# Kernel optimization log

Hardware: AMD Instinct MI355X
Metric: run time of the kernel (lower is better)

## Reference

```python
"""Two-layer interleaved hybrid decoder trunk segment.

Layer i uses token mixer (i mod 2) alone:
  mixer 0: sliding-window (128) grouped-query softmax attention with learned per-head
           sinks and partial rotary (first quarter of each head dim, theta 5e5),
           computed over banded 128-query blocks.
  mixer 1: HGRN2 gated linear recurrence with state expansion (chunkwise form), forget
           gate lower-bounded by a learned per-layer bound that grows with layer index.
Each mixer is widened Mamba-block style: its single combined input projection also
produces a SiLU gate path (branch width) multiplying the branch output before the
output projection. No separate channel mixer. Sandwich RMSNorm around every sub-layer:
  x <- x + RMSNorm_post(mixer(RMSNorm_pre(x)))

Inputs:  x (BATCH, SEQ, D_MODEL) float32, positions (BATCH, SEQ) int32, parameters.
Output:  (BATCH, SEQ, D_MODEL).
"""
import jax, jax.numpy as jnp
from jax import lax

D_MODEL = 1024
BATCH = 32
SEQ = 2048
DEPTH = 2

N_MIXERS = 2
N_ATTN_LAYERS = (DEPTH + 1) // 2
N_REC_LAYERS = DEPTH // 2

HEAD_DIM = 64
N_HEADS = D_MODEL // HEAD_DIM
N_KV_HEADS = 2
GROUP = N_HEADS // N_KV_HEADS
ATTN_WIDTH = N_HEADS * HEAD_DIM
KV_WIDTH = N_KV_HEADS * HEAD_DIM
ATTN_IN = 2 * ATTN_WIDTH + 2 * KV_WIDTH
WINDOW = 128
ATTN_BLOCK = 128
ROPE_THETA = 500000.0
ROPE_DIM = HEAD_DIM // 4

REC_HEADS = 8
REC_KEY_DIM = 128
REC_VALUE_DIM = D_MODEL // REC_HEADS
FORGET_DIM = REC_HEADS * REC_KEY_DIM
REC_WIDTH = REC_HEADS * REC_VALUE_DIM
REC_IN = 2 * FORGET_DIM + 2 * REC_WIDTH
REC_CHUNK = 32

NORM_EPS = 1e-6


def rmsnorm(x, w):
    xf = x.astype(jnp.float32)
    y = xf * lax.rsqrt(jnp.mean(xf * xf, axis=-1, keepdims=True) + NORM_EPS)
    return (y * w.astype(jnp.float32)).astype(x.dtype)


def partial_rope(x, positions):
    half = ROPE_DIM // 2
    inv_freq = ROPE_THETA ** (-(jnp.arange(half, dtype=jnp.float32) * 2.0 / ROPE_DIM))
    ang = positions.astype(jnp.float32)[..., None] * inv_freq
    cos = jnp.cos(ang)[:, :, None, :]
    sin = jnp.sin(ang)[:, :, None, :]
    x1 = x[..., :half].astype(jnp.float32)
    x2 = x[..., half:ROPE_DIM].astype(jnp.float32)
    r1 = x1 * cos - x2 * sin
    r2 = x2 * cos + x1 * sin
    return jnp.concatenate([r1.astype(x.dtype), r2.astype(x.dtype), x[..., ROPE_DIM:]], axis=-1)


def sliding_window_gqa(q, k, v, sinks):
    B, T = q.shape[0], q.shape[1]
    nb = T // ATTN_BLOCK
    qb = q.reshape(B, nb, ATTN_BLOCK, N_KV_HEADS, GROUP, HEAD_DIM).transpose(1, 0, 2, 3, 4, 5)

    def span(t):
        tb = t.reshape(B, nb, ATTN_BLOCK, N_KV_HEADS, HEAD_DIM)
        prev = jnp.pad(tb, ((0, 0), (1, 0), (0, 0), (0, 0), (0, 0)))[:, :-1]
        return jnp.concatenate([prev, tb], axis=2).transpose(1, 0, 2, 3, 4)

    kk, vv = span(k), span(v)
    q_rel = jnp.arange(ATTN_BLOCK)[:, None] + ATTN_BLOCK
    k_rel = jnp.arange(2 * ATTN_BLOCK)[None, :]
    band = (k_rel <= q_rel) & (q_rel - k_rel < WINDOW)
    sink = sinks.astype(jnp.float32).reshape(N_KV_HEADS, GROUP)[None, :, :, None]
    scale = HEAD_DIM ** -0.5

    def block(args):
        qi, ki, vi, idx = args
        s = jnp.einsum('bqhgd,bkhd->bhgqk', qi, ki, preferred_element_type=jnp.float32) * scale
        valid = band & ((idx > 0) | (k_rel >= ATTN_BLOCK))
        s = jnp.where(valid, s, -jnp.inf)
        m = jnp.maximum(jnp.max(s, axis=-1), sink)
        p = jnp.exp(s - m[..., None])
        denom = jnp.sum(p, axis=-1) + jnp.exp(sink - m)
        p = (p / denom[..., None]).astype(vi.dtype)
        return jnp.einsum('bhgqk,bkhd->bqhgd', p, vi)

    out = lax.map(block, (qb, kk, vv, jnp.arange(nb)))
    return out.transpose(1, 0, 2, 3, 4, 5).reshape(B, T, ATTN_WIDTH)


def attention_mixer(h, positions, w_in, b_in, sinks, w_out, b_out):
    B, T = h.shape[0], h.shape[1]
    proj = h @ w_in + b_in
    q, k, v, z = jnp.split(proj, [ATTN_WIDTH, ATTN_WIDTH + KV_WIDTH, ATTN_WIDTH + 2 * KV_WIDTH], axis=-1)
    q = partial_rope(q.reshape(B, T, N_HEADS, HEAD_DIM), positions)
    k = partial_rope(k.reshape(B, T, N_KV_HEADS, HEAD_DIM), positions)
    v = v.reshape(B, T, N_KV_HEADS, HEAD_DIM)
    o = sliding_window_gqa(q, k, v, sinks)
    return (o * jax.nn.silu(z)) @ w_out + b_out


def chunked_gated_recurrence(q, k, v, log_f):
    B, T, H, K = q.shape
    V = v.shape[-1]
    nc = T // REC_CHUNK

    def to_chunks(t):
        return t.reshape(B, nc, REC_CHUNK, H, t.shape[-1]).transpose(1, 0, 3, 2, 4)

    qc, kc, vc, gc = to_chunks(q), to_chunks(k), to_chunks(v), to_chunks(log_f)
    causal = jnp.tril(jnp.ones((REC_CHUNK, REC_CHUNK), dtype=bool))[:, :, None]

    def step(S, inp):
        qi, ki, vi, gi = inp
        b = jnp.cumsum(gi, axis=2)
        b_last = b[:, :, -1:, :]
        o_inter = jnp.einsum('bhck,bhkv->bhcv', qi * jnp.exp(b), S)
        diff = b[:, :, :, None, :] - b[:, :, None, :, :]
        decay = jnp.exp(jnp.where(causal, diff, -jnp.inf))
        scores = jnp.einsum('bhtk,bhtsk->bhts', qi, decay * ki[:, :, None, :, :])
        o_intra = jnp.einsum('bhts,bhsv->bhtv', scores, vi)
        S_new = S * jnp.exp(b_last)[:, :, 0, :, None] + jnp.einsum(
            'bhck,bhcv->bhkv', ki * jnp.exp(b_last - b), vi)
        return S_new, o_inter + o_intra

    S0 = jnp.zeros((B, H, K, V), jnp.float32)
    _, o = lax.scan(step, S0, (qc, kc, vc, gc))
    return o.transpose(1, 0, 3, 2, 4).reshape(B, T, H, V)


def hgrn2_mixer(h, lower_bound, w_in, gnorm_w, w_out):
    B, T = h.shape[0], h.shape[1]
    proj = h @ w_in
    q, f, i, z = jnp.split(proj, [FORGET_DIM, 2 * FORGET_DIM, 2 * FORGET_DIM + REC_WIDTH], axis=-1)
    q = jax.nn.silu(q.astype(jnp.float32)).reshape(B, T, REC_HEADS, REC_KEY_DIM)
    lb = lower_bound.astype(jnp.float32)
    log_f = jnp.logaddexp(jnp.log(lb), jnp.log1p(-lb) + jax.nn.log_sigmoid(f.astype(jnp.float32)))
    k = -jnp.expm1(log_f)
    log_f = log_f.reshape(B, T, REC_HEADS, REC_KEY_DIM)
    k = k.reshape(B, T, REC_HEADS, REC_KEY_DIM)
    v = i.astype(jnp.float32).reshape(B, T, REC_HEADS, REC_VALUE_DIM)
    o = chunked_gated_recurrence(q, k, v, log_f)
    o = o * lax.rsqrt(jnp.mean(o * o, axis=-1, keepdims=True) + NORM_EPS) * gnorm_w.astype(jnp.float32)
    o = o.reshape(B, T, REC_WIDTH) * jax.nn.silu(z.astype(jnp.float32))
    return o.astype(h.dtype) @ w_out


def setup_inputs(seed: int = 0) -> dict:
    key = jax.random.key(seed)
    ks = jax.random.split(key, 16)
    f32 = jnp.float32
    x = jax.random.normal(ks[0], (BATCH, SEQ, D_MODEL), f32)
    offsets = jax.random.randint(ks[1], (BATCH, 1), 0, 4096, dtype=jnp.int32)
    positions = offsets + jnp.arange(SEQ, dtype=jnp.int32)[None, :]
    pre_norm_w = 1.0 + 0.02 * jax.random.normal(ks[2], (DEPTH, D_MODEL), f32)
    post_norm_w = 1.0 + 0.02 * jax.random.normal(ks[3], (DEPTH, D_MODEL), f32)
    attn_w_in = jax.random.normal(ks[4], (N_ATTN_LAYERS, D_MODEL, ATTN_IN), f32) * D_MODEL ** -0.5
    attn_b_in = 0.02 * jax.random.normal(ks[5], (N_ATTN_LAYERS, ATTN_IN), f32)
    attn_sinks = 0.5 * jax.random.normal(ks[6], (N_ATTN_LAYERS, N_HEADS), f32)
    attn_w_out = jax.random.normal(ks[7], (N_ATTN_LAYERS, ATTN_WIDTH, D_MODEL), f32) * ATTN_WIDTH ** -0.5
    attn_b_out = 0.02 * jax.random.normal(ks[8], (N_ATTN_LAYERS, D_MODEL), f32)
    rec_w_in = jax.random.normal(ks[9], (N_REC_LAYERS, D_MODEL, REC_IN), f32) * D_MODEL ** -0.5
    rec_lb_logits = 0.5 * jax.random.normal(ks[10], (DEPTH, FORGET_DIM), f32)
    rec_gnorm_w = 1.0 + 0.02 * jax.random.normal(ks[11], (N_REC_LAYERS, REC_VALUE_DIM), f32)
    rec_w_out = jax.random.normal(ks[12], (N_REC_LAYERS, REC_WIDTH, D_MODEL), f32) * REC_WIDTH ** -0.5
    return {"x": x, "positions": positions, "pre_norm_w": pre_norm_w, "post_norm_w": post_norm_w,
            "attn_w_in": attn_w_in, "attn_b_in": attn_b_in, "attn_sinks": attn_sinks,
            "attn_w_out": attn_w_out, "attn_b_out": attn_b_out, "rec_w_in": rec_w_in,
            "rec_lb_logits": rec_lb_logits, "rec_gnorm_w": rec_gnorm_w, "rec_w_out": rec_w_out}


def reference(x, positions, pre_norm_w, post_norm_w, attn_w_in, attn_b_in, attn_sinks,
              attn_w_out, attn_b_out, rec_w_in, rec_lb_logits, rec_gnorm_w, rec_w_out):
    probs = jax.nn.softmax(rec_lb_logits.astype(jnp.float32), axis=0)
    cum = jnp.cumsum(probs, axis=0)
    lower_bounds = cum - cum[0:1]
    for layer in range(DEPTH):
        h = rmsnorm(x, pre_norm_w[layer])
        j = layer // N_MIXERS
        if layer % N_MIXERS == 0:
            y = attention_mixer(h, positions, attn_w_in[j], attn_b_in[j], attn_sinks[j],
                                attn_w_out[j], attn_b_out[j])
        else:
            y = hgrn2_mixer(h, lower_bounds[layer], rec_w_in[j], rec_gnorm_w[j], rec_w_out[j])
        x = x + rmsnorm(y, post_norm_w[layer])
    return x
```

## Files before the change

kernel.hip:

```cpp
#include <hip/hip_runtime.h>
#include <hip/hip_cooperative_groups.h>
#include <cstdio>
#include <cstdint>
namespace cg = cooperative_groups;

#define LAS __attribute__((address_space(3)))
typedef unsigned short bf16_t;
typedef short bf16x8 __attribute__((ext_vector_type(8)));
typedef float f32x4 __attribute__((ext_vector_type(4)));
typedef float f32x16 __attribute__((ext_vector_type(16)));
typedef unsigned u32x4 __attribute__((ext_vector_type(4)));
typedef unsigned u32x2 __attribute__((ext_vector_type(2)));
typedef float f32x2_t __attribute__((ext_vector_type(2)));
typedef __bf16 bf16x2_t __attribute__((ext_vector_type(2)));
typedef _Float16 f16x2_t __attribute__((ext_vector_type(2)));

constexpr int NB = 32, SEQ = 2048, DM = 1024, MTOK = NB * SEQ;
constexpr int ATTN_IN = 2304, REC_IN = 4096;
constexpr float NORM_EPS = 1e-6f;
constexpr float LOG2E = 1.4426950408889634f;
constexpr float QSCALE = 0.125f * 1.4426950408889634f;

constexpr size_t WS_WIN0 = 0;
constexpr size_t WS_WOUT0 = WS_WIN0 + (size_t)ATTN_IN * DM * 2;
constexpr size_t WS_WIN1 = WS_WOUT0 + (size_t)DM * DM * 2;
constexpr size_t WS_WOUT1 = WS_WIN1 + (size_t)REC_IN * DM * 2;
constexpr size_t WS_ROPE = WS_WOUT1 + (size_t)DM * DM * 2;
constexpr size_t WS_LB = WS_ROPE + (size_t)MTOK * 16 * 4;
constexpr size_t WS_BAR = WS_LB + 4096;
constexpr size_t WS_PART = WS_BAR + 16384;
constexpr size_t WS_H = WS_PART + (size_t)MTOK * 16 * 4;
constexpr size_t WS_Y = WS_H + (size_t)MTOK * DM * 2;
constexpr size_t WS_G1 = WS_Y + (size_t)MTOK * DM * 2;
constexpr size_t WS_BIG = WS_G1 + (size_t)MTOK * DM * 2;
constexpr size_t WS_QKVZ = WS_BIG;
constexpr size_t WS_G0 = WS_QKVZ + (size_t)MTOK * ATTN_IN * 2;
constexpr size_t WS_VT = WS_G0 + (size_t)MTOK * DM * 2;
constexpr size_t WS_END = WS_BIG + (size_t)MTOK * REC_IN * 2;
static_assert(WS_VT + (size_t)MTOK * 128 * 2 <= WS_END, "overlay");

__device__ __forceinline__ unsigned cvtpk(float lo, float hi) { f32x2_t v = {lo, hi}; bf16x2_t b = __builtin_convertvector(v, bf16x2_t); return __builtin_bit_cast(unsigned, b); }
__device__ __forceinline__ unsigned cvtpk_h(float lo, float hi) { f32x2_t v = {lo, hi}; f16x2_t b = __builtin_convertvector(v, f16x2_t); return __builtin_bit_cast(unsigned, b); }
__device__ __forceinline__ float bf_lo(unsigned u) { return __uint_as_float(u << 16); }
__device__ __forceinline__ float bf_hi(unsigned u) { return __uint_as_float(u & 0xffff0000u); }
__device__ __forceinline__ float h_lo(unsigned u) { f16x2_t h = __builtin_bit_cast(f16x2_t, u); return (float)h[0]; }
__device__ __forceinline__ float h_hi(unsigned u) { f16x2_t h = __builtin_bit_cast(f16x2_t, u); return (float)h[1]; }
__device__ __forceinline__ float silu_f(float v) { return v * __builtin_amdgcn_rcpf(1.0f + __expf(-v)); }
__device__ __forceinline__ float wave_sum(float v) {
#pragma unroll
    for (int o = 1; o < 64; o <<= 1) v += __shfl_xor(v, o);
    return v;
}

namespace pg8 {
constexpr int BM = 256, BK = 64, HALF = 128, HTB = HALF * BK * 2, STAGE_BYTES = 8 * HTB, NXCD = 8, WGM = 8;
__host__ __device__ __forceinline__ int lds_byte(int r, int c) { const int st = (r >> 4) * 2 + (c >> 5), rr = r & 15, cc = c & 31, ob = rr * 64 + cc * 2; return st * 1024 + (ob ^ (((ob >> 9) & 1) << 5)); }
__host__ __device__ __forceinline__ void stage_rc(int b, int& R, int& C) { const int st = b / 1024, sb = b % 1024, swz = sb ^ (((sb >> 9) & 1) << 5); R = (st >> 1) * 16 + swz / 64; C = (st & 1) * 32 + (swz % 64) / 2; }
__host__ __device__ __forceinline__ int perm32(int rho) { const int n = rho >> 4, i = rho & 15; return 8 * (i >> 2) + 4 * n + (i & 3); }

struct Unit { int pm, pn; };
struct Gemm { const bf16_t* A; const bf16_t* Bt; int M, N, K; };

struct StaticOrder {
    int nM, nN, nwg, G, c;
    __host__ __device__ void init(int M, int N, int G_, int c_) { nM = M / BM; nN = N / BM; nwg = nM * nN; G = G_; c = c_; }
    __host__ __device__ bool next(int i, Unit& u) const {
        const long L = (long)i * G + c; if (L >= nwg) return false;
        int wgid = (int)L; { const int q = nwg / NXCD, r = nwg % NXCD, xcd = wgid % NXCD, off = wgid / NXCD; wgid = (xcd < r ? xcd * (q + 1) : r * (q + 1) + (xcd - r) * q) + off; }
        const int nig = WGM * nN, gid = wgid / nig, fm = gid * WGM, gsz = (nM - fm) < WGM ? (nM - fm) : WGM;
        u.pm = fm + ((wgid % nig) % gsz); u.pn = (wgid % nig) / gsz; return true;
    }
};

template <class Epi, bool ALIGN_EPI, bool SP2>
__device__ __forceinline__ void gemm_phase(LAS unsigned char* lds, const Gemm g, const StaticOrder& S, const Epi& E) {
    const int tid = threadIdx.x, wid = __builtin_amdgcn_readfirstlane(tid >> 6), lane = tid & 63, wr = wid >> 2, wc = wid & 3, fr = lane & 15, fq = lane >> 4;
    const int K = g.K, nt = K / BK;
    unsigned voffA[2], voffB[2];
#pragma unroll
    for (int i = 0; i < 2; ++i) { int R, C; stage_rc(tid * 16 + i * 8192, R, C); const int Rb = Epi::PERM ? ((R & ~31) + perm32(R & 31)) : R;
        voffA[i] = (unsigned)(R * K + C) * 2u; voffB[i] = (unsigned)(Rb * K + C) * 2u; }
    const size_t kstep = (size_t)(BK * 2);
    const size_t hstep = (size_t)HALF * K * 2;
    const size_t tstep = 2 * hstep;
    const unsigned ldsw = (unsigned)wid * 1024u;
    const int aoff = lds_byte(wr * 64 + fr, fq * 8), boff = lds_byte(wc * 32 + fr, fq * 8);
#define PG8_SA(b, h) (((b) * 2 + (h)) * HTB)
#define PG8_SB(b, h) ((4 + (b) * 2 + (h)) * HTB)
#define PG8_STAGE(bufoff, gbase, voff) do { _Pragma("unroll") for (int _i = 0; _i < 2; ++_i) \
        __builtin_amdgcn_global_load_lds((const unsigned*)((const char*)(gbase) + (voff)[_i]), (LAS unsigned*)(lds + (bufoff) + ldsw + _i * 8192), 16, 0, 0); } while (0)
#define PG8_LDA(dst, b, h) do { _Pragma("unroll") for (int m = 0; m < 4; ++m) _Pragma("unroll") for (int k = 0; k < 2; ++k) dst[m][k] = *(const LAS bf16x8*)(lds + PG8_SA(b, h) + aoff + m * 2048 + k * 1024); } while (0)
#define PG8_LDB(dst, b, h) do { _Pragma("unroll") for (int n = 0; n < 2; ++n) _Pragma("unroll") for (int k = 0; k < 2; ++k) dst[n][k] = *(const LAS bf16x8*)(lds + PG8_SB(b, h) + boff + n * 2048 + k * 1024); } while (0)
#define PG8_MMA(ai, bj, Af, Bf) do { __builtin_amdgcn_s_setprio(1); _Pragma("unroll") for (int m = 0; m < 4; ++m) _Pragma("unroll") for (int n = 0; n < 2; ++n) _Pragma("unroll") for (int k = 0; k < 2; ++k) \
        acc[ai][bj][m][n] = __builtin_amdgcn_mfma_f32_16x16x32_bf16(Bf[n][k], Af[m][k], acc[ai][bj][m][n], 0, 0, 0); __builtin_amdgcn_s_setprio(0); } while (0)
#define PG8_WAIT_V(n) asm volatile("s_waitcnt vmcnt(" #n ")" ::: "memory")
#define PG8_WAIT_L(n) asm volatile("s_waitcnt lgkmcnt(" #n ")" ::: "memory")
#define PG8_BAR __builtin_amdgcn_s_barrier()
#define PG8_SCHED __builtin_amdgcn_sched_barrier(0)
    Unit cur, nxt; int ui = 0;
    if (!S.next(0, cur)) return;
    f32x4 acc[2][2][4][2];
#pragma unroll
    for (int a = 0; a < 2; ++a)
#pragma unroll
        for (int b = 0; b < 2; ++b)
#pragma unroll
            for (int m = 0; m < 4; ++m)
#pragma unroll
                for (int n = 0; n < 2; ++n) acc[a][b][m][n] = (f32x4){0.f, 0.f, 0.f, 0.f};
    bf16x8 At[4][2], B0[2][2], B1[2][2];
    const char* cA = (const char*)g.A + (size_t)cur.pm * tstep; const char* cB = (const char*)g.Bt + (size_t)cur.pn * tstep;
    if constexpr (SP2) {
        PG8_STAGE(PG8_SB(0, 0), cB, voffB); PG8_STAGE(PG8_SB(0, 1), cB + hstep, voffB); PG8_STAGE(PG8_SA(0, 0), cA, voffA); PG8_STAGE(PG8_SA(0, 1), cA + hstep, voffA);
        if (wr == 1) PG8_BAR;
        PG8_WAIT_V(2); PG8_BAR;
        PG8_STAGE(PG8_SB(1, 0), cB + kstep, voffB); PG8_STAGE(PG8_SA(1, 0), cA + kstep, voffA); PG8_STAGE(PG8_SB(1, 1), cB + hstep + kstep, voffB);
        PG8_WAIT_V(6); PG8_BAR;
    } else {
        PG8_STAGE(PG8_SB(0, 0), cB, voffB); PG8_STAGE(PG8_SA(0, 0), cA, voffA); PG8_STAGE(PG8_SB(0, 1), cB + hstep, voffB); PG8_STAGE(PG8_SA(0, 1), cA + hstep, voffA);
        if (wr == 1) PG8_BAR;
        PG8_WAIT_V(4); PG8_BAR;
        PG8_STAGE(PG8_SB(1, 0), cB + kstep, voffB); PG8_STAGE(PG8_SA(1, 0), cA + kstep, voffA); PG8_STAGE(PG8_SB(1, 1), cB + hstep + kstep, voffB);
        PG8_WAIT_V(6); PG8_BAR;
    }
    for (;;) {
        const bool has_next = S.next(ui + 1, nxt);
        const char* nA = has_next ? (const char*)g.A + (size_t)nxt.pm * tstep : cA; const char* nB = has_next ? (const char*)g.Bt + (size_t)nxt.pn * tstep : cB;
        for (int t = 0; t < nt; t += 2) {
            const bool last = (t == nt - 2);
            const char* a1 = cA + (size_t)(t + 1) * kstep;
            const char* a2 = last ? nA : cA + (size_t)(t + 2) * kstep; const char* b2 = last ? nB : cB + (size_t)(t + 2) * kstep;
            const char* a3 = a2 + kstep; const char* b3 = b2 + kstep;
            if constexpr (SP2) {
            PG8_LDB(B0, 0, 0); PG8_LDB(B1, 0, 1); PG8_SCHED; PG8_LDA(At, 0, 0); PG8_STAGE(PG8_SA(1, 1), a1 + hstep, voffA);
            PG8_WAIT_V(8); PG8_WAIT_L(0); PG8_BAR; PG8_MMA(0, 0, At, B0); PG8_MMA(0, 1, At, B1); PG8_BAR; PG8_SCHED;
            PG8_LDA(At, 0, 1); PG8_STAGE(PG8_SB(0, 0), b2, voffB); PG8_STAGE(PG8_SB(0, 1), b2 + hstep, voffB); PG8_STAGE(PG8_SA(0, 0), a2, voffA);
            PG8_WAIT_V(8); PG8_WAIT_L(0); PG8_BAR; PG8_MMA(1, 0, At, B0); PG8_MMA(1, 1, At, B1); PG8_BAR; PG8_SCHED;
            PG8_LDB(B0, 1, 0); PG8_LDB(B1, 1, 1); PG8_SCHED; PG8_LDA(At, 1, 0); PG8_STAGE(PG8_SA(0, 1), a2 + hstep, voffA);
            PG8_WAIT_V(8); PG8_WAIT_L(0); PG8_BAR; PG8_MMA(0, 0, At, B0); PG8_MMA(0, 1, At, B1); PG8_BAR; PG8_SCHED;
            PG8_LDA(At, 1, 1); PG8_STAGE(PG8_SB(1, 0), b3, voffB); PG8_STAGE(PG8_SB(1, 1), b3 + hstep, voffB); PG8_STAGE(PG8_SA(1, 0), a3, voffA);
            PG8_WAIT_V(8); PG8_WAIT_L(0); PG8_BAR; PG8_MMA(1, 0, At, B0); PG8_MMA(1, 1, At, B1); PG8_BAR; PG8_SCHED;
            } else {
            PG8_LDB(B0, 0, 0); PG8_SCHED; PG8_LDA(At, 0, 0); PG8_STAGE(PG8_SA(1, 1), a1 + hstep, voffA);
            PG8_WAIT_L(8); PG8_BAR; PG8_WAIT_L(0); PG8_MMA(0, 0, At, B0); PG8_BAR; PG8_SCHED;
            PG8_LDB(B1, 0, 1); PG8_STAGE(PG8_SB(0, 0), b2, voffB);
            PG8_BAR; PG8_WAIT_L(0); PG8_MMA(0, 1, At, B1); PG8_BAR;
            PG8_LDA(At, 0, 1); PG8_STAGE(PG8_SA(0, 0), a2, voffA);
            PG8_BAR; PG8_WAIT_L(0); PG8_MMA(1, 0, At, B0); PG8_BAR; PG8_SCHED;
            PG8_STAGE(PG8_SB(0, 1), b2 + hstep, voffB);
            PG8_WAIT_V(6); PG8_BAR; PG8_MMA(1, 1, At, B1); PG8_BAR;
            PG8_LDB(B0, 1, 0); PG8_SCHED; PG8_LDA(At, 1, 0); PG8_STAGE(PG8_SA(0, 1), a2 + hstep, voffA);
            PG8_WAIT_L(8); PG8_BAR; PG8_WAIT_L(0); PG8_MMA(0, 0, At, B0); PG8_BAR; PG8_SCHED;
            PG8_LDB(B1, 1, 1); PG8_STAGE(PG8_SB(1, 0), b3, voffB);
            PG8_BAR; PG8_WAIT_L(0); PG8_MMA(0, 1, At, B1); PG8_BAR;
            PG8_LDA(At, 1, 1); PG8_STAGE(PG8_SA(1, 0), a3, voffA);
            PG8_BAR; PG8_WAIT_L(0); PG8_MMA(1, 0, At, B0); PG8_BAR; PG8_SCHED;
            PG8_STAGE(PG8_SB(1, 1), b3 + hstep, voffB);
            PG8_WAIT_V(6); PG8_BAR; PG8_MMA(1, 1, At, B1); PG8_BAR;
            }
        }
        if constexpr (ALIGN_EPI) { if (wr == 0) PG8_BAR; }
        E(acc, cur, wr, wc, fr, fq);
        if (!has_next) break;
#pragma unroll
        for (int a = 0; a < 2; ++a)
#pragma unroll
            for (int b = 0; b < 2; ++b)
#pragma unroll
                for (int m = 0; m < 4; ++m)
#pragma unroll
                    for (int n = 0; n < 2; ++n) acc[a][b][m][n] = (f32x4){0.f, 0.f, 0.f, 0.f};
        cur = nxt; cA = nA; cB = nB; ++ui;
        if constexpr (ALIGN_EPI) { if (wr == 1) PG8_BAR; }
    }
    PG8_WAIT_V(0);
    if constexpr (!ALIGN_EPI) { if (wr == 0) PG8_BAR; }
    PG8_BAR;
#undef PG8_SA
#undef PG8_SB
#undef PG8_STAGE
#undef PG8_LDA
#undef PG8_LDB
#undef PG8_MMA
#undef PG8_WAIT_V
#undef PG8_WAIT_L
#undef PG8_BAR
#undef PG8_SCHED
}

struct EpiAttnIn {
    static constexpr bool PERM = true;
    bf16_t* O; bf16_t* VT; const float* bias; const float* rope;
    __device__ __forceinline__ void operator()(const f32x4 (&acc)[2][2][4][2], const Unit& u, int wr, int wc, int fr, int fq) const {
        const int row0 = u.pm * BM + wr * 64 + fr;
#pragma unroll
        for (int bj = 0; bj < 2; ++bj) {
            const int cbase = u.pn * BM + bj * HALF;
            const int c0 = cbase + wc * 32 + 8 * fq;
            const f32x4 bv0 = *(const f32x4*)(bias + c0), bv1 = *(const f32x4*)(bias + c0 + 4);
            const int kind = cbase < 1024 ? 0 : (cbase < 1152 ? 1 : (cbase < 1280 ? 2 : 3));
            const bool ropew = (kind <= 1) && ((wc & 1) == 0);
#pragma unroll
            for (int ai = 0; ai < 2; ++ai)
#pragma unroll
                for (int m = 0; m < 4; ++m) {
                    const int row = row0 + ai * HALF + m * 16;
                    f32x4 v0 = acc[ai][bj][m][0] + bv0, v1 = acc[ai][bj][m][1] + bv1;
                    if (ropew) {
                        f32x4 p0, p1;
#pragma unroll
                        for (int i = 0; i < 4; ++i) { p0[i] = __shfl_xor(v0[i], 16); p1[i] = __shfl_xor(v1[i], 16); }
                        if (fq < 2) {
                            const float* rp = rope + (size_t)row * 16;
                            const f32x4 c0v = *(const f32x4*)(rp), c1v = *(const f32x4*)(rp + 4), s0v = *(const f32x4*)(rp + 8), s1v = *(const f32x4*)(rp + 12);
                            const float sg = (fq == 0) ? -1.f : 1.f;
                            v0 = v0 * c0v + sg * (p0 * s0v); v1 = v1 * c1v + sg * (p1 * s1v);
                        }
                    }
                    if (kind == 0) { v0 = v0 * QSCALE; v1 = v1 * QSCALE; }
                    if (kind == 3) {
#pragma unroll
                        for (int i = 0; i < 4; ++i) { v0[i] = silu_f(v0[i]); v1[i] = silu_f(v1[i]); }
                    }
                    if (kind == 2) {
                        const int b = row >> 11, t = row & 2047, dd = (c0 - 1152);
                        bf16_t* vp = VT + ((size_t)(b * 128 + dd)) * SEQ + t;
#pragma unroll
                        for (int i = 0; i < 4; ++i) { vp[(size_t)i * SEQ] = (bf16_t)(cvtpk(v0[i], 0.f) & 0xffffu); vp[(size_t)(i + 4) * SEQ] = (bf16_t)(cvtpk(v1[i], 0.f) & 0xffffu); }
                    } else {
                        u32x4 w; w.x = cvtpk(v0[0], v0[1]); w.y = cvtpk(v0[2], v0[3]); w.z = cvtpk(v1[0], v1[1]); w.w = cvtpk(v1[2], v1[3]);
                        *(u32x4*)(O + (size_t)row * ATTN_IN + c0) = w;
                    }
                }
        }
    }
};
struct EpiRecIn {
    static constexpr bool PERM = true;
    bf16_t* O; const float* lb;
    __device__ __forceinline__ void operator()(const f32x4 (&acc)[2][2][4][2], const Unit& u, int wr, int wc, int fr, int fq) const {
        const int row0 = u.pm * BM + wr * 64 + fr;
        const int seg = u.pn >> 2;
#pragma unroll
        for (int bj = 0; bj < 2; ++bj) {
            const int c0 = u.pn * BM + bj * HALF + wc * 32 + 8 * fq;
            f32x4 l0 = (f32x4){0.f, 0.f, 0.f, 0.f}, l1 = l0;
            if (seg == 1) { l0 = *(const f32x4*)(lb + (c0 - 1024)); l1 = *(const f32x4*)(lb + (c0 - 1024) + 4); }
#pragma unroll
            for (int ai = 0; ai < 2; ++ai)
#pragma unroll
                for (int m = 0; m < 4; ++m) {
                    const int row = row0 + ai * HALF + m * 16;
                    f32x4 v0 = acc[ai][bj][m][0], v1 = acc[ai][bj][m][1];
                    u32x4 w;
                    if (seg == 1) {
#pragma unroll
                        for (int i = 0; i < 4; ++i) {
                            const float s0 = __builtin_amdgcn_rcpf(1.0f + __expf(-v0[i])), s1 = __builtin_amdgcn_rcpf(1.0f + __expf(-v1[i]));
                            v0[i] = __log2f(l0[i] + (1.0f - l0[i]) * s0); v1[i] = __log2f(l1[i] + (1.0f - l1[i]) * s1);
                        }
                        w.x = cvtpk_h(v0[0], v0[1]); w.y = cvtpk_h(v0[2], v0[3]); w.z = cvtpk_h(v1[0], v1[1]); w.w = cvtpk_h(v1[2], v1[3]);
                    } else {
                        if (seg != 2) {
#pragma unroll
                            for (int i = 0; i < 4; ++i) { v0[i] = silu_f(v0[i]); v1[i] = silu_f(v1[i]); }
                        }
                        w.x = cvtpk(v0[0], v0[1]); w.y = cvtpk(v0[2], v0[3]); w.z = cvtpk(v1[0], v1[1]); w.w = cvtpk(v1[2], v1[3]);
                    }
                    *(u32x4*)(O + ((size_t)((row >> 11) * 8 + (u.pn & 3) * 2 + bj) * SEQ + (row & 2047)) * 512 + seg * 128 + wc * 32 + 8 * fq) = w;
                }
        }
    }
};
struct EpiOut {
    static constexpr bool PERM = true;
    bf16_t* O; const float* bias; float* part;
    __device__ __forceinline__ void operator()(const f32x4 (&acc)[2][2][4][2], const Unit& u, int wr, int wc, int fr, int fq) const {
        const int row0 = u.pm * BM + wr * 64 + fr;
        f32x4 bv[2][2];
#pragma unroll
        for (int bj = 0; bj < 2; ++bj) { const int c0 = u.pn * BM + bj * HALF + wc * 32 + 8 * fq;
            bv[bj][0] = bias ? *(const f32x4*)(bias + c0) : (f32x4){0.f, 0.f, 0.f, 0.f}; bv[bj][1] = bias ? *(const f32x4*)(bias + c0 + 4) : (f32x4){0.f, 0.f, 0.f, 0.f}; }
#pragma unroll
        for (int ai = 0; ai < 2; ++ai)
#pragma unroll
            for (int m = 0; m < 4; ++m) {
                const int row = row0 + ai * HALF + m * 16;
                float ss = 0.f;
#pragma unroll
                for (int bj = 0; bj < 2; ++bj) {
                    const int c0 = u.pn * BM + bj * HALF + wc * 32 + 8 * fq;
                    const f32x4 v0 = acc[ai][bj][m][0] + bv[bj][0], v1 = acc[ai][bj][m][1] + bv[bj][1];
                    ss += (v0[0] * v0[0] + v0[1] * v0[1]) + (v0[2] * v0[2] + v0[3] * v0[3]) + (v1[0] * v1[0] + v1[1] * v1[1]) + (v1[2] * v1[2] + v1[3] * v1[3]);
                    u32x4 w; w.x = cvtpk(v0[0], v0[1]); w.y = cvtpk(v0[2], v0[3]); w.z = cvtpk(v1[0], v1[1]); w.w = cvtpk(v1[2], v1[3]);
                    *(u32x4*)(O + (size_t)row * DM + c0) = w;
                }
                ss += __shfl_xor(ss, 16); ss += __shfl_xor(ss, 32);
                if (fq == 0) part[(size_t)row * 16 + u.pn * 4 + wc] = ss;
            }
    }
};
}

__device__ __forceinline__ void transpose_item(const float* W, int K, int N, bf16_t* WT, LAS float* scr, int item, int lane) {
    const int nblk = N / 32, kb = item / nblk, nb = item % nblk, k0 = 64 * kb, n0 = 32 * nb;
#pragma unroll 8
    for (int i = 0; i < 32; ++i) { const int kk = 2 * i + (lane >> 5); scr[kk * 33 + (lane & 31)] = W[(size_t)(k0 + kk) * N + n0 + (lane & 31)]; }
    asm volatile("s_waitcnt lgkmcnt(0)" ::: "memory");
    const int c = lane & 7;
#pragma unroll
    for (int j = 0; j < 4; ++j) { const int n = (lane >> 3) + 8 * j; const LAS float* s = scr + (8 * c) * 33 + n;
        u32x4 o; o.x = cvtpk(s[0 * 33], s[1 * 33]); o.y = cvtpk(s[2 * 33], s[3 * 33]); o.z = cvtpk(s[4 * 33], s[5 * 33]); o.w = cvtpk(s[6 * 33], s[7 * 33]);
        *(u32x4*)(WT + (size_t)(n0 + n) * K + k0 + 8 * c) = o; }
    asm volatile("s_waitcnt lgkmcnt(0)" ::: "memory");
}

struct Args {
    const float* x; const int* pos; const float* pre_w; const float* post_w; const float* a_win; const float* a_bin; const float* a_sinks;
    const float* a_wout; const float* a_bout; const float* r_win; const float* r_lbl; const float* r_gw; const float* r_wout;
    float* out; unsigned char* ws; int ph_lo, ph_hi;
};

__device__ __forceinline__ void load_w16(const float* w, int lane, f32x4 (&r)[2][2]) {
#pragma unroll
    for (int j = 0; j < 2; ++j)
#pragma unroll
        for (int h = 0; h < 2; ++h) r[j][h] = *(const f32x4*)(w + 512 * j + 8 * lane + 4 * h);
}

__device__ __forceinline__ void p_prologue(const Args& a, LAS unsigned char* lds, int G) {
    const int tid = threadIdx.x, lane = tid & 63, wid = __builtin_amdgcn_readfirstlane(tid >> 6);
    LAS float* scr = (LAS float*)(lds + wid * 16384);
    const int gw = blockIdx.x * 8 + wid, NGW = G * 8;
    constexpr int I_A = (DM / 64) * (ATTN_IN / 32), I_O = (DM / 64) * (DM / 32), I_R = (DM / 64) * (REC_IN / 32);
    constexpr int NITEMS = I_A + I_O + I_R + I_O;
    for (int it = gw; it < NITEMS; it += NGW) {
        int r = it;
        if (r < I_A) { transpose_item(a.a_win, DM, ATTN_IN, (bf16_t*)(a.ws + WS_WIN0), scr, r, lane); continue; } r -= I_A;
        if (r < I_O) { transpose_item(a.a_wout, DM, DM, (bf16_t*)(a.ws + WS_WOUT0), scr, r, lane); continue; } r -= I_O;
        if (r < I_R) { transpose_item(a.r_win, DM, REC_IN, (bf16_t*)(a.ws + WS_WIN1), scr, r, lane); continue; } r -= I_R;
        transpose_item(a.r_wout, DM, DM, (bf16_t*)(a.ws + WS_WOUT1), scr, r, lane);
    }
    {
        float* rope = (float*)(a.ws + WS_ROPE);
        const int gt = blockIdx.x * 512 + tid, NGT = G * 512;
        for (int e = gt; e < MTOK * 8; e += NGT) {
            const int row = e >> 3, i = e & 7;
            const float invf = (i == 0) ? 1.0f : (i == 1) ? 0.19392274474868576f : (i == 2) ? 0.03760603093086393f : (i == 3) ? 0.007292664737217109f :
                               (i == 4) ? 0.001414213562373095f : (i == 5) ? 0.0002742481756762073f : (i == 6) ? 5.318295896944988e-05f : 1.031338537721246e-05f;
            const float ang = (float)a.pos[row] * invf;
            rope[(size_t)row * 16 + i] = cosf(ang); rope[(size_t)row * 16 + 8 + i] = sinf(ang);
        }
        float* lb = (float*)(a.ws + WS_LB);
        for (int e = gt; e < DM; e += NGT) { const float l0 = a.r_lbl[e], l1 = a.r_lbl[DM + e]; lb[e] = 1.0f / (1.0f + expf(l0 - l1)); }
    }
    {
        f32x4 wv[2][2]; load_w16(a.pre_w, lane, wv);
        bf16_t* H = (bf16_t*)(a.ws + WS_H);
        for (int row = gw; row < MTOK; row += NGW) {
            const float* xr = a.x + (size_t)row * DM;
            f32x4 xv[2][2]; float ss = 0.f;
#pragma unroll
            for (int j = 0; j < 2; ++j)
#pragma unroll
                for (int h = 0; h < 2; ++h) { xv[j][h] = *(const f32x4*)(xr + 512 * j + 8 * lane + 4 * h); const f32x4 t = xv[j][h]; ss += (t[0] * t[0] + t[1] * t[1]) + (t[2] * t[2] + t[3] * t[3]); }
            const float rstd = rsqrtf(wave_sum(ss) * (1.0f / DM) + NORM_EPS);
#pragma unroll
            for (int j = 0; j < 2; ++j) {
                const f32x4 h0 = xv[j][0] * rstd * wv[j][0], h1 = xv[j][1] * rstd * wv[j][1];
                u32x4 w; w.x = cvtpk(h0[0], h0[1]); w.y = cvtpk(h0[2], h0[3]); w.z = cvtpk(h1[0], h1[1]); w.w = cvtpk(h1[2], h1[3]);
                *(u32x4*)(H + (size_t)row * DM + 512 * j + 8 * lane) = w;
            }
        }
    }
}

template <bool WITH_H>
__device__ __forceinline__ void p_residual(const bf16_t* Y, const float* part, const float* xin, const float* post_w, const float* pre_w_next, float* xout, bf16_t* Hout, int G) {
    const int tid = threadIdx.x, lane = tid & 63, wid = __builtin_amdgcn_readfirstlane(tid >> 6);
    const int gw = blockIdx.x * 8 + wid, NGW = G * 8;
    f32x4 wp[2][2], wn[2][2]; load_w16(post_w, lane, wp);
    if (WITH_H) load_w16(pre_w_next, lane, wn);
    for (int row = gw; row < MTOK; row += NGW) {
        const float ps = (lane < 16) ? part[(size_t)row * 16 + lane] : 0.f;
        u32x4 yv[2]; f32x4 xv[2][2];
#pragma unroll
        for (int j = 0; j < 2; ++j) { yv[j] = *(const u32x4*)(Y + (size_t)row * DM + 512 * j + 8 * lane);
#pragma unroll
            for (int h = 0; h < 2; ++h) xv[j][h] = *(const f32x4*)(xin + (size_t)row * DM + 512 * j + 8 * lane + 4 * h); }
        const float rstd = rsqrtf(wave_sum(ps) * (1.0f / DM) + NORM_EPS);
        float ss = 0.f;
#pragma unroll
        for (int j = 0; j < 2; ++j) {
            const f32x4 y0 = (f32x4){bf_lo(yv[j].x), bf_hi(yv[j].x), bf_lo(yv[j].y), bf_hi(yv[j].y)}, y1 = (f32x4){bf_lo(yv[j].z), bf_hi(yv[j].z), bf_lo(yv[j].w), bf_hi(yv[j].w)};
            xv[j][0] = xv[j][0] + y0 * rstd * wp[j][0]; xv[j][1] = xv[j][1] + y1 * rstd * wp[j][1];
#pragma unroll
            for (int h = 0; h < 2; ++h) { const f32x4 t = xv[j][h]; ss += (t[0] * t[0] + t[1] * t[1]) + (t[2] * t[2] + t[3] * t[3]); *(f32x4*)(xout + (size_t)row * DM + 512 * j + 8 * lane + 4 * h) = t; }
        }
        if (WITH_H) {
            const float r2 = rsqrtf(wave_sum(ss) * (1.0f / DM) + NORM_EPS);
#pragma unroll
            for (int j = 0; j < 2; ++j) {
                const f32x4 h0 = xv[j][0] * r2 * wn[j][0], h1 = xv[j][1] * r2 * wn[j][1];
                u32x4 w; w.x = cvtpk(h0[0], h0[1]); w.y = cvtpk(h0[2], h0[3]); w.z = cvtpk(h1[0], h1[1]); w.w = cvtpk(h1[2], h1[3]);
                *(u32x4*)(Hout + (size_t)row * DM + 512 * j + 8 * lane) = w;
            }
        }
    }
}

constexpr int AK_STRIDE = 144, AV_STRIDE = 520, AK_BYTES = 256 * AK_STRIDE, AV_BYTES = 64 * AV_STRIDE;
__device__ __forceinline__ void p_attention(LAS unsigned char* lds, const bf16_t* QKVZ, const bf16_t* VT, const float* sinks, bf16_t* G0, int G) {
    const int tid = threadIdx.x, lane = tid & 63, wid = __builtin_amdgcn_readfirstlane(tid >> 6), r32 = lane & 31, hi = lane >> 5;
    LAS unsigned char* Ks = lds; LAS unsigned char* Vs = lds + AK_BYTES;
    const float NEG = -INFINITY;
    for (int u = blockIdx.x; u < NB * 16 * 2; u += G) {
        const int kvh = u & 1, n = (u >> 1) & 15, b = u >> 5;
        const size_t rowb = (size_t)b * SEQ;
        const int kstart = n * 128 - 128;
#pragma unroll
        for (int i = 0; i < 4; ++i) {
            const int idx = tid + 512 * i, kr = idx >> 3, ch = idx & 7, tok = kstart + kr;
            u32x4 v = (u32x4){0u, 0u, 0u, 0u};
            if (tok >= 0) v = *(const u32x4*)(QKVZ + (rowb + tok) * ATTN_IN + 1024 + kvh * 64 + ch * 8);
            *(LAS u32x4*)(Ks + kr * AK_STRIDE + ch * 16) = v;
        }
#pragma unroll
        for (int i = 0; i < 4; ++i) {
            const int idx = tid + 512 * i, d = idx >> 5, ch = idx & 31, tok = kstart + ch * 8;
            u32x4 v = (u32x4){0u, 0u, 0u, 0u};
            if (tok >= 0) v = *(const u32x4*)(VT + ((size_t)(b * 128 + kvh * 64 + d)) * SEQ + tok);
            *(LAS u32x2*)(Vs + d * AV_STRIDE + ch * 16) = (u32x2){v.x, v.y};
            *(LAS u32x2*)(Vs + d * AV_STRIDE + ch * 16 + 8) = (u32x2){v.z, v.w};
        }
        __syncthreads();
        const int hq = kvh * 8 + wid;
        const float sink2 = sinks[hq] * LOG2E;
        for (int j = 0; j < 4; ++j) {
            const size_t row = rowb + n * 128 + 32 * j + r32;
            bf16x8 qf[4];
#pragma unroll
            for (int d0 = 0; d0 < 4; ++d0) qf[d0] = *(const bf16x8*)(QKVZ + row * ATTN_IN + hq * 64 + d0 * 16 + hi * 8);
            f32x16 st[5];
#pragma unroll
            for (int tt = 0; tt < 5; ++tt) {
                const bool tv = (n > 0) || (j + tt >= 4);
                if (tv) {
#pragma unroll
                    for (int r = 0; r < 16; ++r) st[tt][r] = 0.f;
#pragma unroll
                    for (int d0 = 0; d0 < 4; ++d0) {
                        const bf16x8 kf = *(const LAS bf16x8*)(Ks + (32 * (j + tt) + r32) * AK_STRIDE + d0 * 32 + hi * 16);
                        st[tt] = __builtin_amdgcn_mfma_f32_32x32x16_bf16(kf, qf[d0], st[tt], 0, 0, 0);
                    }
                } else {
#pragma unroll
                    for (int r = 0; r < 16; ++r) st[tt][r] = NEG;
                }
            }
            float mx = sink2;
#pragma unroll
            for (int r = 0; r < 16; ++r) {
                const int kk = (r & 3) + 8 * (r >> 2) + 4 * hi;
                if (!(kk > r32)) st[0][r] = NEG;
                if (!(kk <= r32)) st[4][r] = NEG;
            }
#pragma unroll
            for (int tt = 0; tt < 5; ++tt)
#pragma unroll
                for (int r = 0; r < 16; ++r) mx = fmaxf(mx, st[tt][r]);
            mx = fmaxf(mx, __shfl_xor(mx, 32));
            float l = 0.f;
#pragma unroll
            for (int tt = 0; tt < 5; ++tt)
#pragma unroll
                for (int r = 0; r < 16; ++r) { const float p = __builtin_amdgcn_exp2f(st[tt][r] - mx); st[tt][r] = p; l += p; }
            l += __shfl_xor(l, 32);
            l += __builtin_amdgcn_exp2f(sink2 - mx);
            const float inv = 1.0f / l;
            f32x16 ot[2];
#pragma unroll
            for (int r = 0; r < 16; ++r) { ot[0][r] = 0.f; ot[1][r] = 0.f; }
#pragma unroll
            for (int tt = 0; tt < 5; ++tt) {
                const bool tv = (n > 0) || (j + tt >= 4);
                if (tv) {
#pragma unroll
                    for (int ks = 0; ks < 2; ++ks) {
                        u32x4 pw; pw.x = cvtpk(st[tt][8 * ks + 0], st[tt][8 * ks + 1]); pw.y = cvtpk(st[tt][8 * ks + 2], st[tt][8 * ks + 3]);
                        pw.z = cvtpk(st[tt][8 * ks + 4], st[tt][8 * ks + 5]); pw.w = cvtpk(st[tt][8 * ks + 6], st[tt][8 * ks + 7]);
                        const bf16x8 pf = __builtin_bit_cast(bf16x8, pw);
#pragma unroll
                        for (int blk = 0; blk < 2; ++blk) {
                            const LAS unsigned char* vp = Vs + (32 * blk + r32) * AV_STRIDE + (32 * (j + tt) + 16 * ks + 4 * hi) * 2;
                            const u32x2 lo = *(const LAS u32x2*)vp, hh = *(const LAS u32x2*)(vp + 16);
                            const bf16x8 vf = __builtin_bit_cast(bf16x8, (u32x4){lo.x, lo.y, hh.x, hh.y});
                            ot[blk] = __builtin_amdgcn_mfma_f32_32x32x16_bf16(vf, pf, ot[blk], 0, 0, 0);
                        }
                    }
                }
            }
#pragma unroll
            for (int blk = 0; blk < 2; ++blk)
#pragma unroll
                for (int rq = 0; rq < 4; ++rq) {
                    const int d = 32 * blk + 8 * rq + 4 * hi;
                    const u32x2 z = *(const u32x2*)(QKVZ + row * ATTN_IN + 1280 + hq * 64 + d);
                    const float o0 = ot[blk][4 * rq + 0] * inv * bf_lo(z.x), o1 = ot[blk][4 * rq + 1] * inv * bf_hi(z.x);
                    const float o2 = ot[blk][4 * rq + 2] * inv * bf_lo(z.y), o3 = ot[blk][4 * rq + 3] * inv * bf_hi(z.y);
                    *(u32x2*)(G0 + row * DM + hq * 64 + d) = (u32x2){cvtpk(o0, o1), cvtpk(o2, o3)};
                }
        }
        __syncthreads();
    }
}

constexpr int RC = 32, RQ_STRIDE = 272, R_OSTRIDE = 528;
constexpr int R_QD = 0, R_QR = R_QD + RC * RQ_STRIDE, R_KR = R_QR + RC * RQ_STRIDE, R_KD = R_KR + RC * RQ_STRIDE, R_V = R_KD + RC * RQ_STRIDE, R_PS = R_V + RC * RQ_STRIDE,
              R_DEC = R_PS + 8 * 128 * 4, R_O = R_DEC + 512, R_END = R_O + RC * R_OSTRIDE;
#define LDS_BAR() do { asm volatile("s_waitcnt lgkmcnt(0)" ::: "memory"); __builtin_amdgcn_s_barrier(); asm volatile("" ::: "memory"); } while (0)
typedef short v4i16_t __attribute__((ext_vector_type(4)));
__device__ __forceinline__ u32x2 tr4(const LAS unsigned char* p) { return __builtin_bit_cast(u32x2, __builtin_amdgcn_ds_read_tr16_b64_v4i16((LAS v4i16_t*)p)); }
__device__ __forceinline__ bf16x8 tr8(const LAS unsigned char* p0, const LAS unsigned char* p1) { const u32x2 a = tr4(p0), b = tr4(p1); return __builtin_bit_cast(bf16x8, (u32x4){a.x, a.y, b.x, b.y}); }
struct RecRegs { unsigned q[4], g[4], v[4]; u32x4 z; };
__device__ __forceinline__ void rec_load(RecRegs& R, const bf16_t* REC, size_t crow, int wid, int lane, int tid) {
#pragma unroll
    for (int i = 0; i < 4; ++i) {
        const bf16_t* rp = REC + (crow + 4 * wid + i) * 512 + 2 * lane;
        R.q[i] = *(const unsigned*)(rp); R.g[i] = *(const unsigned*)(rp + 128); R.v[i] = *(const unsigned*)(rp + 256);
    }
}
__device__ __forceinline__ void rec_load_z(RecRegs& R, const bf16_t* REC, size_t crow, int tid) {
    R.z = *(const u32x4*)(REC + (crow + (tid >> 4)) * 512 + 384 + 8 * (tid & 15));
}
__device__ __forceinline__ void rec_finalize(LAS unsigned char* lds, const u32x4& z, const f32x4& gw0, const f32x4& gw1, bf16_t* G1row, int tid) {
    const LAS unsigned char* op = lds + R_O + (tid >> 4) * R_OSTRIDE + (tid & 15) * 32;
    const f32x4 a = *(const LAS f32x4*)op, b = *(const LAS f32x4*)(op + 16);
    float ss = (a[0] * a[0] + a[1] * a[1]) + (a[2] * a[2] + a[3] * a[3]) + (b[0] * b[0] + b[1] * b[1]) + (b[2] * b[2] + b[3] * b[3]);
#pragma unroll
    for (int o = 1; o < 16; o <<= 1) ss += __shfl_xor(ss, o);
    const float rs = rsqrtf(ss * (1.0f / 128.0f) + NORM_EPS);
    const f32x4 x = a * rs * gw0, y = b * rs * gw1;
    u32x4 w;
    w.x = cvtpk(x[0] * bf_lo(z.x), x[1] * bf_hi(z.x)); w.y = cvtpk(x[2] * bf_lo(z.y), x[3] * bf_hi(z.y));
    w.z = cvtpk(y[0] * bf_lo(z.z), y[1] * bf_hi(z.z)); w.w = cvtpk(y[2] * bf_lo(z.w), y[3] * bf_hi(z.w));
    *(u32x4*)G1row = w;
}
__device__ __forceinline__ void rec_chunk(LAS unsigned char* lds, const bf16_t* REC, size_t hrow, bf16_t* G1t, int c, RecRegs& cur, RecRegs& P, f32x4 (&S)[8],
                                          const f32x4& gw0, const f32x4& gw1, int tid, int lane, int wid, int c16, int quad) {
    constexpr int NC = SEQ / RC;
    const int cn = (c + 2 < NC) ? c + 2 : NC - 1;
    const int tr_row = (c16 >> 2), tr_col = 4 * (c16 & 3);
    rec_load(P, REC, hrow + (size_t)cn * RC, wid, lane, tid);
    float g0[4], g1[4], c0 = 0.f, c1 = 0.f, cs0[4], cs1[4];
#pragma unroll
    for (int i = 0; i < 4; ++i) { g0[i] = h_lo(cur.g[i]); g1[i] = h_hi(cur.g[i]); c0 += g0[i]; c1 += g1[i]; cs0[i] = c0; cs1[i] = c1; }
    *(LAS f32x2_t*)(lds + R_PS + (wid * 128 + 2 * lane) * 4) = (f32x2_t){c0, c1};
    LDS_BAR();
    if (c > 0) rec_finalize(lds, P.z, gw0, gw1, G1t + (size_t)(c - 1) * RC * DM, tid);
    rec_load_z(P, REC, hrow + (size_t)cn * RC, tid);
    float pre0 = 0.f, pre1 = 0.f, ref0 = 0.f, ref1 = 0.f, tot0 = 0.f, tot1 = 0.f;
#pragma unroll
    for (int p = 0; p < 8; ++p) {
        const f32x2_t s = *(const LAS f32x2_t*)(lds + R_PS + (p * 128 + 2 * lane) * 4);
        if (p < wid) { pre0 += s.x; pre1 += s.y; }
        if (p < 4) { ref0 += s.x; ref1 += s.y; }
        tot0 += s.x; tot1 += s.y;
    }
    const float er0 = __builtin_amdgcn_exp2f(ref0), er1 = __builtin_amdgcn_exp2f(ref1);
    const float et0 = __builtin_amdgcn_exp2f(tot0 - ref0), et1 = __builtin_amdgcn_exp2f(tot1 - ref1);
    pre0 -= ref0; pre1 -= ref1;
#pragma unroll
    for (int i = 0; i < 4; ++i) {
        const int t = 4 * wid + i;
        const float d0 = pre0 + cs0[i], d1 = pre1 + cs1[i];
        const float qr0 = bf_lo(cur.q[i]) * __builtin_amdgcn_exp2f(fminf(d0, 100.f)), qr1 = bf_hi(cur.q[i]) * __builtin_amdgcn_exp2f(fminf(d1, 100.f));
        const float kr0 = (1.0f - __builtin_amdgcn_exp2f(g0[i])) * __builtin_amdgcn_exp2f(fminf(-d0, 100.f)), kr1 = (1.0f - __builtin_amdgcn_exp2f(g1[i])) * __builtin_amdgcn_exp2f(fminf(-d1, 100.f));
        *(LAS unsigned*)(lds + R_QR + t * RQ_STRIDE + lane * 4) = cvtpk(qr0, qr1);
        *(LAS unsigned*)(lds + R_KR + t * RQ_STRIDE + lane * 4) = cvtpk(kr0, kr1);
        *(LAS unsigned*)(lds + R_QD + t * RQ_STRIDE + lane * 4) = cvtpk(qr0 * er0, qr1 * er1);
        *(LAS unsigned*)(lds + R_KD + t * RQ_STRIDE + lane * 4) = cvtpk(kr0 * et0, kr1 * et1);
        *(LAS unsigned*)(lds + R_V + t * RQ_STRIDE + lane * 4) = cur.v[i];
    }
    if (wid == 0) *(LAS f32x2_t*)(lds + R_DEC + 2 * lane * 4) = (f32x2_t){__builtin_amdgcn_exp2f(tot0), __builtin_amdgcn_exp2f(tot1)};
    LDS_BAR();
    f32x4 s00 = (f32x4){0.f, 0.f, 0.f, 0.f}, s01 = s00, s11 = s00;
#pragma unroll
    for (int kk = 0; kk < 4; ++kk) {
        const bf16x8 ka0 = *(const LAS bf16x8*)(lds + R_KR + (c16) * RQ_STRIDE + kk * 64 + quad * 16);
        const bf16x8 ka1 = *(const LAS bf16x8*)(lds + R_KR + (16 + c16) * RQ_STRIDE + kk * 64 + quad * 16);
        const bf16x8 qb0 = *(const LAS bf16x8*)(lds + R_QR + (c16) * RQ_STRIDE + kk * 64 + quad * 16);
        const bf16x8 qb1 = *(const LAS bf16x8*)(lds + R_QR + (16 + c16) * RQ_STRIDE + kk * 64 + quad * 16);
        s00 = __builtin_amdgcn_mfma_f32_16x16x32_bf16(ka0, qb0, s00, 0, 0, 0);
        s01 = __builtin_amdgcn_mfma_f32_16x16x32_bf16(ka0, qb1, s01, 0, 0, 0);
        s11 = __builtin_amdgcn_mfma_f32_16x16x32_bf16(ka1, qb1, s11, 0, 0, 0);
    }
#pragma unroll
    for (int r = 0; r < 4; ++r) { if (4 * quad + r > c16) { s00[r] = 0.f; s11[r] = 0.f; } }
    u32x4 pw0, pw1;
    pw0.x = cvtpk(s00[0], s00[1]); pw0.y = cvtpk(s00[2], s00[3]); pw0.z = 0u; pw0.w = 0u;
    pw1.x = cvtpk(s01[0], s01[1]); pw1.y = cvtpk(s01[2], s01[3]); pw1.z = cvtpk(s11[0], s11[1]); pw1.w = cvtpk(s11[2], s11[3]);
    f32x4 o0 = (f32x4){0.f, 0.f, 0.f, 0.f}, o1 = o0;
#pragma unroll
    for (int jj = 0; jj < 4; ++jj) {
        u32x4 sw; sw.x = cvtpk(S[2 * jj][0], S[2 * jj][1]); sw.y = cvtpk(S[2 * jj][2], S[2 * jj][3]); sw.z = cvtpk(S[2 * jj + 1][0], S[2 * jj + 1][1]); sw.w = cvtpk(S[2 * jj + 1][2], S[2 * jj + 1][3]);
        const bf16x8 sb = __builtin_bit_cast(bf16x8, sw);
        const LAS unsigned char* qp0 = lds + R_QD + (c16) * RQ_STRIDE + (32 * jj + 4 * quad) * 2;
        const LAS unsigned char* qp1 = lds + R_QD + (16 + c16) * RQ_STRIDE + (32 * jj + 4 * quad) * 2;
        const u32x2 a0 = *(const LAS u32x2*)qp0, a1 = *(const LAS u32x2*)(qp0 + 32), a2 = *(const LAS u32x2*)qp1, a3 = *(const LAS u32x2*)(qp1 + 32);
        o0 = __builtin_amdgcn_mfma_f32_16x16x32_bf16(__builtin_bit_cast(bf16x8, (u32x4){a0.x, a0.y, a1.x, a1.y}), sb, o0, 0, 0, 0);
        o1 = __builtin_amdgcn_mfma_f32_16x16x32_bf16(__builtin_bit_cast(bf16x8, (u32x4){a2.x, a2.y, a3.x, a3.y}), sb, o1, 0, 0, 0);
    }
    {
        const LAS unsigned char* vp = lds + R_V + (4 * quad + tr_row) * RQ_STRIDE + (16 * wid + tr_col) * 2;
        const bf16x8 vb = tr8(vp, vp + 16 * RQ_STRIDE);
        o0 = __builtin_amdgcn_mfma_f32_16x16x32_bf16(__builtin_bit_cast(bf16x8, pw0), vb, o0, 0, 0, 0);
        o1 = __builtin_amdgcn_mfma_f32_16x16x32_bf16(__builtin_bit_cast(bf16x8, pw1), vb, o1, 0, 0, 0);
    }
#pragma unroll
    for (int r = 0; r < 4; ++r) {
        *(LAS float*)(lds + R_O + (4 * quad + r) * R_OSTRIDE + (16 * wid + c16) * 4) = o0[r];
        *(LAS float*)(lds + R_O + (16 + 4 * quad + r) * R_OSTRIDE + (16 * wid + c16) * 4) = o1[r];
    }
    {
        const LAS unsigned char* vp = lds + R_V + (8 * quad + tr_row) * RQ_STRIDE + (16 * wid + tr_col) * 2;
        const bf16x8 vb = tr8(vp, vp + 4 * RQ_STRIDE);
        const LAS unsigned char* kp = lds + R_KD + (8 * quad + tr_row) * RQ_STRIDE + tr_col * 2;
#pragma unroll
        for (int kt = 0; kt < 8; ++kt) {
            const f32x4 dv = *(const LAS f32x4*)(lds + R_DEC + (16 * kt + 4 * quad) * 4);
            const bf16x8 ka = tr8(kp + kt * 32, kp + kt * 32 + 4 * RQ_STRIDE);
            S[kt] = __builtin_amdgcn_mfma_f32_16x16x32_bf16(ka, vb, S[kt] * dv, 0, 0, 0);
        }
    }
}
__device__ __forceinline__ void p_recurrence(LAS unsigned char* lds, const bf16_t* REC, const float* gnw, bf16_t* G1, int G) {
    const int tid = threadIdx.x, lane = tid & 63, wid = __builtin_amdgcn_readfirstlane(tid >> 6), c16 = lane & 15, quad = lane >> 4;
    constexpr int NC = SEQ / RC;
    static_assert(NC % 3 == 1, "chunk loop is unrolled by 3 with one tail chunk");
    for (int u = blockIdx.x; u < NB * 8; u += G) {
        const int b = u >> 3, h = u & 7;
        const size_t hrow = (size_t)u * SEQ;
        const f32x4 gw0 = *(const f32x4*)(gnw + 8 * (tid & 15)), gw1 = *(const f32x4*)(gnw + 8 * (tid & 15) + 4);
        bf16_t* G1t = G1 + ((size_t)b * SEQ + (tid >> 4)) * DM + h * 128 + 8 * (tid & 15);
        f32x4 S[8];
#pragma unroll
        for (int kt = 0; kt < 8; ++kt) S[kt] = (f32x4){0.f, 0.f, 0.f, 0.f};
        RecRegs A, B, C;
        rec_load(A, REC, hrow, wid, lane, tid); rec_load_z(A, REC, hrow, tid);
        rec_load(B, REC, hrow + RC, wid, lane, tid); rec_load_z(B, REC, hrow + RC, tid);
        C.z = (u32x4){0u, 0u, 0u, 0u};
        for (int c = 0; c < NC - 1; c += 3) {
            rec_chunk(lds, REC, hrow, G1t, c, A, C, S, gw0, gw1, tid, lane, wid, c16, quad);
            rec_chunk(lds, REC, hrow, G1t, c + 1, B, A, S, gw0, gw1, tid, lane, wid, c16, quad);
            rec_chunk(lds, REC, hrow, G1t, c + 2, C, B, S, gw0, gw1, tid, lane, wid, c16, quad);
        }
        rec_chunk(lds, REC, hrow, G1t, NC - 1, A, C, S, gw0, gw1, tid, lane, wid, c16, quad);
        LDS_BAR();
        rec_finalize(lds, A.z, gw0, gw1, G1t + (size_t)(NC - 1) * RC * DM, tid);
        LDS_BAR();
    }
}

#define XB_TMO      128
#define XB_XCNT(j)  (256  + 64 * (j))
#define XB_XSUB(j)  (1280 + 64 * (j))
#define XB_XGEN(j)  (2304 + 64 * (j))
#define XB_TOP      3328
#define XB_TOPGEN   3392
#define XCD_BAR_WORDS 3456
#define XB_SPIN_CAP (1u << 18)
__device__ __forceinline__ unsigned xb_ld(unsigned* p)              { return __hip_atomic_load(p, __ATOMIC_RELAXED, __HIP_MEMORY_SCOPE_AGENT); }
__device__ __forceinline__ unsigned xb_add(unsigned* p, unsigned v) { return __hip_atomic_fetch_add(p, v, __ATOMIC_RELAXED, __HIP_MEMORY_SCOPE_AGENT); }
__device__ __forceinline__ unsigned xb_xcc_id() { return (unsigned)__builtin_amdgcn_s_getreg((3 << 11) | 20) & 0xFu; }
#define XB_SPIN(cond, bar) do { unsigned _sp = 0; while (cond) { __builtin_amdgcn_s_sleep(1); \
    if ((++_sp & 255u) == 0u) { if (xb_ld(&(bar)[XB_TMO])) break; if (_sp > XB_SPIN_CAP) { atomicAdd(&(bar)[XB_TMO], 1u); break; } } } } while (0)
struct XcdBarrier { unsigned* bar; unsigned x; volatile LAS unsigned* st; };
__device__ __forceinline__ XcdBarrier xcd_barrier_post(unsigned* bar, volatile LAS unsigned* st) {
    XcdBarrier b; b.bar = bar; b.x = xb_xcc_id(); b.st = st;
    if (threadIdx.x == 0) (void)xb_add(&bar[XB_XCNT(b.x)], 1u);
    return b;
}
__device__ __forceinline__ void xcd_barrier_complete(unsigned* bar, unsigned x, unsigned& nloc, unsigned& nx) {
    const unsigned G = gridDim.x * gridDim.y * gridDim.z;
    unsigned sum, cnt, mine, sp = 0u;
    for (;;) {
        sum = 0u; cnt = 0u; mine = 0u;
#pragma unroll
        for (unsigned j = 0; j < 16; ++j) { const unsigned c = xb_ld(&bar[XB_XCNT(j)]); sum += c; cnt += (c > 0u) ? 1u : 0u; mine = (j == x) ? c : mine; }
        if (sum == G) break;
        __builtin_amdgcn_s_sleep(1);
        if ((++sp & 255u) == 0u) { if (xb_ld(&bar[XB_TMO])) break; if (sp > XB_SPIN_CAP) { atomicAdd(&bar[XB_TMO], 1u); break; } }
    }
    nloc = mine > 0u ? mine : 1u; nx = cnt > 0u ? cnt : 1u;
}
__device__ __forceinline__ void xcd_barrier(const XcdBarrier& b) {
    asm volatile("s_waitcnt vmcnt(0)" ::: "memory");
    __syncthreads();
    if (threadIdx.x == 0) {
        unsigned* bar = b.bar;
        __builtin_amdgcn_s_waitcnt(0);
        unsigned nloc = b.st[0], nx = b.st[1];
        if (nloc == 0u) { xcd_barrier_complete(bar, b.x, nloc, nx); b.st[0] = nloc; b.st[1] = nx; }
        const unsigned old = xb_add(&bar[XB_XSUB(b.x)], 1u);
        const unsigned gen = old / nloc;
        if (old + 1u == (gen + 1u) * nloc) {
            __builtin_amdgcn_fence(__ATOMIC_RELEASE, "agent");
            asm volatile("s_waitcnt vmcnt(0)" ::: "memory");
            const unsigned og = xb_add(&bar[XB_TOP], 1u);
            const unsigned tg = og / nx;
            if (og + 1u == (tg + 1u) * nx) xb_add(&bar[XB_TOPGEN], 1u);
            else XB_SPIN(xb_ld(&bar[XB_TOPGEN]) == tg, bar);
            __builtin_amdgcn_fence(__ATOMIC_ACQUIRE, "agent");
            xb_add(&bar[XB_XGEN(b.x)], 1u);
            asm volatile("s_waitcnt vmcnt(0)" ::: "memory");
        } else {
            XB_SPIN(xb_ld(&bar[XB_XGEN(b.x)]) == gen, bar);
            __builtin_amdgcn_fence(__ATOMIC_ACQUIRE, "agent");
            asm volatile("s_waitcnt vmcnt(0)" ::: "memory");
        }
    }
    __syncthreads();
}

constexpr int MISC_OFF = 131072 + 320;
constexpr int LDS_BYTES = 147456;
static_assert(pg8::STAGE_BYTES <= LDS_BYTES && AK_BYTES + AV_BYTES <= LDS_BYTES && R_END <= LDS_BYTES, "LDS map");
constexpr int N_PHASES = 9;
#define PROBE_LO -1
#define PROBE_HI 6

__global__ void __launch_bounds__(512, 2) hybrid_fwd(Args a) {
    extern __shared__ __attribute__((aligned(16))) unsigned char lds_raw[];
    LAS unsigned char* lds = (LAS unsigned char*)lds_raw;
    cg::grid_group grid = cg::this_grid();
    const int G = gridDim.x;
    const int lo = a.ph_lo, hi = a.ph_hi;
    unsigned char* ws = a.ws;
#define IN(k) (lo <= (k) && (k) < hi)
#define SEAM(k) do { if (IN(k) && IN((k) + 1)) xcd_barrier(xbar); } while (0)
    unsigned* barw = (unsigned*)(ws + WS_BAR);
    volatile LAS unsigned* misc = (volatile LAS unsigned*)(lds + MISC_OFF);
    if (blockIdx.x == 0) for (int i = threadIdx.x; i < XCD_BAR_WORDS; i += 512) __hip_atomic_store(barw + i, 0u, __ATOMIC_RELAXED, __HIP_MEMORY_SCOPE_AGENT);
    if (threadIdx.x < 2) misc[threadIdx.x] = 0u;
    __syncthreads();
    if (IN(0)) { p_prologue(a, lds, G); __syncthreads(); }
    grid.sync();
    XcdBarrier xbar = xcd_barrier_post(barw, misc);
    if (IN(1)) {
        pg8::Gemm g{(const bf16_t*)(ws + WS_H), (const bf16_t*)(ws + WS_WIN0), MTOK, ATTN_IN, DM}; pg8::StaticOrder S; S.init(MTOK, ATTN_IN, G, (int)blockIdx.x);
        pg8::EpiAttnIn E{(bf16_t*)(ws + WS_QKVZ), (bf16_t*)(ws + WS_VT), a.a_bin, (const float*)(ws + WS_ROPE)};
        pg8::gemm_phase<pg8::EpiAttnIn, true, true>(lds, g, S, E);
    }
    SEAM(1);
    if (IN(2)) p_attention(lds, (const bf16_t*)(ws + WS_QKVZ), (const bf16_t*)(ws + WS_VT), a.a_sinks, (bf16_t*)(ws + WS_G0), G);
    SEAM(2);
    if (IN(3)) {
        pg8::Gemm g{(const bf16_t*)(ws + WS_G0), (const bf16_t*)(ws + WS_WOUT0), MTOK, DM, DM}; pg8::StaticOrder S; S.init(MTOK, DM, G, (int)blockIdx.x);
        pg8::EpiOut E{(bf16_t*)(ws + WS_Y), a.a_bout, (float*)(ws + WS_PART)};
        pg8::gemm_phase<pg8::EpiOut, true, true>(lds, g, S, E);
    }
    SEAM(3);
    if (IN(4)) p_residual<true>((const bf16_t*)(ws + WS_Y), (const float*)(ws + WS_PART), a.x, a.post_w, a.pre_w + DM, a.out, (bf16_t*)(ws + WS_H), G);
    SEAM(4);
    if (IN(5)) {
        pg8::Gemm g{(const bf16_t*)(ws + WS_H), (const bf16_t*)(ws + WS_WIN1), MTOK, REC_IN, DM}; pg8::StaticOrder S; S.init(MTOK, REC_IN, G, (int)blockIdx.x);
        pg8::EpiRecIn E{(bf16_t*)(ws + WS_BIG), (const float*)(ws + WS_LB)};
        pg8::gemm_phase<pg8::EpiRecIn, true, true>(lds, g, S, E);
    }
    SEAM(5);
    if (IN(6)) p_recurrence(lds, (const bf16_t*)(ws + WS_BIG), a.r_gw, (bf16_t*)(ws + WS_G1), G);
    SEAM(6);
    if (IN(7)) {
        pg8::Gemm g{(const bf16_t*)(ws + WS_G1), (const bf16_t*)(ws + WS_WOUT1), MTOK, DM, DM}; pg8::StaticOrder S; S.init(MTOK, DM, G, (int)blockIdx.x);
        pg8::EpiOut E{(bf16_t*)(ws + WS_Y), nullptr, (float*)(ws + WS_PART)};
        pg8::gemm_phase<pg8::EpiOut, true, true>(lds, g, S, E);
    }
    SEAM(7);
    if (IN(8)) p_residual<false>((const bf16_t*)(ws + WS_Y), (const float*)(ws + WS_PART), a.out, a.post_w + DM, nullptr, a.out, nullptr, G);
#undef IN
#undef SEAM
}

extern "C" void kernel_launch(void* const* d_in, const int* in_sizes, int n_in, void* d_out, int out_size, void* d_ws, size_t ws_size, hipStream_t stream) {
    static int grid = 0;
    if (grid == 0) {
        if (n_in != 13 || in_sizes[0] != MTOK * DM || out_size != MTOK * DM || ws_size < WS_END) { fprintf(stderr, "kernel_launch: unexpected shapes (n_in %d, ws %zu < %zu)\n", n_in, ws_size, (size_t)WS_END); grid = -1; return; }
        int dev = 0, cus = 0, per_cu = 0;
        hipGetDevice(&dev); hipDeviceGetAttribute(&cus, hipDeviceAttributeMultiprocessorCount, dev);
        if (hipFuncSetAttribute((const void*)hybrid_fwd, hipFuncAttributeMaxDynamicSharedMemorySize, LDS_BYTES) != hipSuccess) { fprintf(stderr, "kernel_launch: hipFuncSetAttribute failed\n"); grid = -1; return; }
        if (hipOccupancyMaxActiveBlocksPerMultiprocessor(&per_cu, (const void*)hybrid_fwd, 512, LDS_BYTES) != hipSuccess || per_cu < 1) { fprintf(stderr, "kernel_launch: occupancy query says %d\n", per_cu); per_cu = 1; }
        (void)hipGetLastError();
        grid = cus * 1;
    }
    if (grid < 0) return;
    Args a{};
    a.x = (const float*)d_in[0]; a.pos = (const int*)d_in[1]; a.pre_w = (const float*)d_in[2]; a.post_w = (const float*)d_in[3];
    a.a_win = (const float*)d_in[4]; a.a_bin = (const float*)d_in[5]; a.a_sinks = (const float*)d_in[6]; a.a_wout = (const float*)d_in[7]; a.a_bout = (const float*)d_in[8];
    a.r_win = (const float*)d_in[9]; a.r_lbl = (const float*)d_in[10]; a.r_gw = (const float*)d_in[11]; a.r_wout = (const float*)d_in[12];
    a.out = (float*)d_out; a.ws = (unsigned char*)d_ws;
    void* args[] = {&a};
#if PROBE_LO >= 0
    a.ph_lo = 0; a.ph_hi = PROBE_HI;
    (void)hipLaunchCooperativeKernel((const void*)hybrid_fwd, dim3(grid), dim3(512), args, LDS_BYTES, stream);
    a.ph_lo = PROBE_LO; a.ph_hi = N_PHASES;
#else
    a.ph_lo = 0; a.ph_hi = N_PHASES;
#endif
    hipError_t e = hipLaunchCooperativeKernel((const void*)hybrid_fwd, dim3(grid), dim3(512), args, LDS_BYTES, stream);
    if (e != hipSuccess) fprintf(stderr, "kernel_launch: cooperative launch failed: %s (grid %d)\n", hipGetErrorString(e), grid);
}
```

Baseline: 1.826 ms.

## Drop V transpose, read V via LDS transpose loads, permute RoPE columns into weights

```diff
diff --git a/kernel.hip b/kernel.hip
--- a/kernel.hip
+++ b/kernel.hip
@@ -27,7 +27,8 @@
 constexpr size_t WS_WOUT1 = WS_WIN1 + (size_t)REC_IN * DM * 2;
 constexpr size_t WS_ROPE = WS_WOUT1 + (size_t)DM * DM * 2;
 constexpr size_t WS_LB = WS_ROPE + (size_t)MTOK * 16 * 4;
-constexpr size_t WS_BAR = WS_LB + 4096;
+constexpr size_t WS_BIASP = WS_LB + 4096;
+constexpr size_t WS_BAR = WS_BIASP + 12288;
 constexpr size_t WS_PART = WS_BAR + 16384;
 constexpr size_t WS_H = WS_PART + (size_t)MTOK * 16 * 4;
 constexpr size_t WS_Y = WS_H + (size_t)MTOK * DM * 2;
@@ -51,6 +52,8 @@
     for (int o = 1; o < 64; o <<= 1) v += __shfl_xor(v, o);
     return v;
 }
+
+__host__ __device__ __forceinline__ int rope_src_col(int c) { return (c < 1152 && (c & 63) < 16) ? ((c & ~15) | (((c & 15) >> 1) + 8 * (c & 1))) : c; }
 
 namespace pg8 {
 constexpr int BM = 256, BK = 64, HALF = 128, HTB = HALF * BK * 2, STAGE_BYTES = 8 * HTB, NXCD = 8, WGM = 8;
@@ -190,52 +193,45 @@
 
 struct EpiAttnIn {
     static constexpr bool PERM = true;
-    bf16_t* O; bf16_t* VT; const float* bias; const float* rope;
+    bf16_t* O; const float* bias; const unsigned* rope;
     __device__ __forceinline__ void operator()(const f32x4 (&acc)[2][2][4][2], const Unit& u, int wr, int wc, int fr, int fq) const {
         const int row0 = u.pm * BM + wr * 64 + fr;
-#pragma unroll
-        for (int bj = 0; bj < 2; ++bj) {
-            const int cbase = u.pn * BM + bj * HALF;
-            const int c0 = cbase + wc * 32 + 8 * fq;
-            const f32x4 bv0 = *(const f32x4*)(bias + c0), bv1 = *(const f32x4*)(bias + c0 + 4);
-            const int kind = cbase < 1024 ? 0 : (cbase < 1152 ? 1 : (cbase < 1280 ? 2 : 3));
-            const bool ropew = (kind <= 1) && ((wc & 1) == 0);
-#pragma unroll
-            for (int ai = 0; ai < 2; ++ai)
-#pragma unroll
-                for (int m = 0; m < 4; ++m) {
-                    const int row = row0 + ai * HALF + m * 16;
-                    f32x4 v0 = acc[ai][bj][m][0] + bv0, v1 = acc[ai][bj][m][1] + bv1;
-                    if (ropew) {
-                        f32x4 p0, p1;
-#pragma unroll
-                        for (int i = 0; i < 4; ++i) { p0[i] = __shfl_xor(v0[i], 16); p1[i] = __shfl_xor(v1[i], 16); }
-                        if (fq < 2) {
-                            const float* rp = rope + (size_t)row * 16;
-                            const f32x4 c0v = *(const f32x4*)(rp), c1v = *(const f32x4*)(rp + 4), s0v = *(const f32x4*)(rp + 8), s1v = *(const f32x4*)(rp + 12);
-                            const float sg = (fq == 0) ? -1.f : 1.f;
-                            v0 = v0 * c0v + sg * (p0 * s0v); v1 = v1 * c1v + sg * (p1 * s1v);
-                        }
+        const int cb0 = u.pn * BM, cb1 = u.pn * BM + HALF;
+        const int kind0 = cb0 < 1024 ? 0 : (cb0 < 1152 ? 1 : (cb0 < 1280 ? 2 : 3)), kind1 = cb1 < 1024 ? 0 : (cb1 < 1152 ? 1 : (cb1 < 1280 ? 2 : 3));
+        const bool ropew = (kind0 <= 1) && ((wc & 1) == 0);
+        f32x4 bv[2][2];
+#pragma unroll
+        for (int bj = 0; bj < 2; ++bj) { const int c0 = u.pn * BM + bj * HALF + wc * 32 + 8 * fq; bv[bj][0] = *(const f32x4*)(bias + c0); bv[bj][1] = *(const f32x4*)(bias + c0 + 4); }
+#pragma unroll
+        for (int ai = 0; ai < 2; ++ai)
+#pragma unroll
+            for (int m = 0; m < 4; ++m) {
+                const int row = row0 + ai * HALF + m * 16;
+                u32x4 cs = (u32x4){0u, 0u, 0u, 0u};
+                if (ropew && fq < 2) cs = *(const u32x4*)(rope + (size_t)row * 8 + 4 * fq);
+#pragma unroll
+                for (int bj = 0; bj < 2; ++bj) {
+                    const int kind = bj ? kind1 : kind0;
+                    const int c0 = u.pn * BM + bj * HALF + wc * 32 + 8 * fq;
+                    f32x4 v0 = acc[ai][bj][m][0] + bv[bj][0], v1 = acc[ai][bj][m][1] + bv[bj][1];
+                    if (ropew && kind <= 1 && fq < 2) {
+                        const float c0f = h_lo(cs.x), s0f = h_hi(cs.x), c1f = h_lo(cs.y), s1f = h_hi(cs.y), c2f = h_lo(cs.z), s2f = h_hi(cs.z), c3f = h_lo(cs.w), s3f = h_hi(cs.w);
+                        const f32x4 t0 = v0, t1 = v1;
+                        v0[0] = t0[0] * c0f - t0[1] * s0f; v0[1] = t0[1] * c0f + t0[0] * s0f; v0[2] = t0[2] * c1f - t0[3] * s1f; v0[3] = t0[3] * c1f + t0[2] * s1f;
+                        v1[0] = t1[0] * c2f - t1[1] * s2f; v1[1] = t1[1] * c2f + t1[0] * s2f; v1[2] = t1[2] * c3f - t1[3] * s3f; v1[3] = t1[3] * c3f + t1[2] * s3f;
                     }
                     if (kind == 0) { v0 = v0 * QSCALE; v1 = v1 * QSCALE; }
                     if (kind == 3) {
 #pragma unroll
                         for (int i = 0; i < 4; ++i) { v0[i] = silu_f(v0[i]); v1[i] = silu_f(v1[i]); }
                     }
-                    if (kind == 2) {
-                        const int b = row >> 11, t = row & 2047, dd = (c0 - 1152);
-                        bf16_t* vp = VT + ((size_t)(b * 128 + dd)) * SEQ + t;
-#pragma unroll
-                        for (int i = 0; i < 4; ++i) { vp[(size_t)i * SEQ] = (bf16_t)(cvtpk(v0[i], 0.f) & 0xffffu); vp[(size_t)(i + 4) * SEQ] = (bf16_t)(cvtpk(v1[i], 0.f) & 0xffffu); }
-                    } else {
-                        u32x4 w; w.x = cvtpk(v0[0], v0[1]); w.y = cvtpk(v0[2], v0[3]); w.z = cvtpk(v1[0], v1[1]); w.w = cvtpk(v1[2], v1[3]);
-                        *(u32x4*)(O + (size_t)row * ATTN_IN + c0) = w;
-                    }
+                    u32x4 w; w.x = cvtpk(v0[0], v0[1]); w.y = cvtpk(v0[2], v0[3]); w.z = cvtpk(v1[0], v1[1]); w.w = cvtpk(v1[2], v1[3]);
+                    *(u32x4*)(O + (size_t)row * ATTN_IN + c0) = w;
                 }
-        }
+            }
     }
 };
-struct EpiRecIn {
+template <bool NOSTORE> struct EpiRecInT {
     static constexpr bool PERM = true;
     bf16_t* O; const float* lb;
     __device__ __forceinline__ void operator()(const f32x4 (&acc)[2][2][4][2], const Unit& u, int wr, int wc, int fr, int fq) const {
@@ -267,6 +263,7 @@
                         }
                         w.x = cvtpk(v0[0], v0[1]); w.y = cvtpk(v0[2], v0[3]); w.z = cvtpk(v1[0], v1[1]); w.w = cvtpk(v1[2], v1[3]);
                     }
+                    if (!NOSTORE || (w.x == 0x12345678u && w.y == 0x9abcdef0u))
                     *(u32x4*)(O + ((size_t)((row >> 11) * 8 + (u.pn & 3) * 2 + bj) * SEQ + (row & 2047)) * 512 + seg * 128 + wc * 32 + 8 * fq) = w;
                 }
         }
@@ -300,12 +297,29 @@
             }
     }
 };
-}
-
+struct EpiNull {
+    static constexpr bool PERM = true;
+    float* sink;
+    __device__ __forceinline__ void operator()(const f32x4 (&acc)[2][2][4][2], const Unit& u, int wr, int wc, int fr, int fq) const {
+        f32x4 s = (f32x4){0.f, 0.f, 0.f, 0.f};
+#pragma unroll
+        for (int ai = 0; ai < 2; ++ai)
+#pragma unroll
+            for (int bj = 0; bj < 2; ++bj)
+#pragma unroll
+                for (int m = 0; m < 4; ++m) { s += acc[ai][bj][m][0]; s += acc[ai][bj][m][1]; }
+        if (s[0] + s[1] + s[2] + s[3] == 123456.789f) sink[u.pm] = s[0];
+    }
+};
+typedef EpiRecInT<false> EpiRecIn;
+}
+
+template <bool ROPE_PERM>
 __device__ __forceinline__ void transpose_item(const float* W, int K, int N, bf16_t* WT, LAS float* scr, int item, int lane) {
     const int nblk = N / 32, kb = item / nblk, nb = item % nblk, k0 = 64 * kb, n0 = 32 * nb;
+    const int ncol = ROPE_PERM ? rope_src_col(n0 + (lane & 31)) : n0 + (lane & 31);
 #pragma unroll 8
-    for (int i = 0; i < 32; ++i) { const int kk = 2 * i + (lane >> 5); scr[kk * 33 + (lane & 31)] = W[(size_t)(k0 + kk) * N + n0 + (lane & 31)]; }
+    for (int i = 0; i < 32; ++i) { const int kk = 2 * i + (lane >> 5); scr[kk * 33 + (lane & 31)] = W[(size_t)(k0 + kk) * N + ncol]; }
     asm volatile("s_waitcnt lgkmcnt(0)" ::: "memory");
     const int c = lane & 7;
 #pragma unroll
@@ -318,7 +332,7 @@
 struct Args {
     const float* x; const int* pos; const float* pre_w; const float* post_w; const float* a_win; const float* a_bin; const float* a_sinks;
     const float* a_wout; const float* a_bout; const float* r_win; const float* r_lbl; const float* r_gw; const float* r_wout;
-    float* out; unsigned char* ws; int ph_lo, ph_hi;
+    float* out; unsigned char* ws; int ph_lo, ph_hi, flags, pad;
 };
 
 __device__ __forceinline__ void load_w16(const float* w, int lane, f32x4 (&r)[2][2]) {
@@ -336,21 +350,23 @@
     constexpr int NITEMS = I_A + I_O + I_R + I_O;
     for (int it = gw; it < NITEMS; it += NGW) {
         int r = it;
-        if (r < I_A) { transpose_item(a.a_win, DM, ATTN_IN, (bf16_t*)(a.ws + WS_WIN0), scr, r, lane); continue; } r -= I_A;
-        if (r < I_O) { transpose_item(a.a_wout, DM, DM, (bf16_t*)(a.ws + WS_WOUT0), scr, r, lane); continue; } r -= I_O;
-        if (r < I_R) { transpose_item(a.r_win, DM, REC_IN, (bf16_t*)(a.ws + WS_WIN1), scr, r, lane); continue; } r -= I_R;
-        transpose_item(a.r_wout, DM, DM, (bf16_t*)(a.ws + WS_WOUT1), scr, r, lane);
+        if (r < I_A) { transpose_item<true>(a.a_win, DM, ATTN_IN, (bf16_t*)(a.ws + WS_WIN0), scr, r, lane); continue; } r -= I_A;
+        if (r < I_O) { transpose_item<false>(a.a_wout, DM, DM, (bf16_t*)(a.ws + WS_WOUT0), scr, r, lane); continue; } r -= I_O;
+        if (r < I_R) { transpose_item<false>(a.r_win, DM, REC_IN, (bf16_t*)(a.ws + WS_WIN1), scr, r, lane); continue; } r -= I_R;
+        transpose_item<false>(a.r_wout, DM, DM, (bf16_t*)(a.ws + WS_WOUT1), scr, r, lane);
     }
     {
-        float* rope = (float*)(a.ws + WS_ROPE);
+        unsigned* rope = (unsigned*)(a.ws + WS_ROPE);
         const int gt = blockIdx.x * 512 + tid, NGT = G * 512;
         for (int e = gt; e < MTOK * 8; e += NGT) {
             const int row = e >> 3, i = e & 7;
             const float invf = (i == 0) ? 1.0f : (i == 1) ? 0.19392274474868576f : (i == 2) ? 0.03760603093086393f : (i == 3) ? 0.007292664737217109f :
                                (i == 4) ? 0.001414213562373095f : (i == 5) ? 0.0002742481756762073f : (i == 6) ? 5.318295896944988e-05f : 1.031338537721246e-05f;
             const float ang = (float)a.pos[row] * invf;
-            rope[(size_t)row * 16 + i] = cosf(ang); rope[(size_t)row * 16 + 8 + i] = sinf(ang);
-        }
+            rope[e] = cvtpk_h(cosf(ang), sinf(ang));
+        }
+        float* biasp = (float*)(a.ws + WS_BIASP);
+        for (int e = gt; e < ATTN_IN; e += NGT) biasp[e] = a.a_bin[rope_src_col(e)];
         float* lb = (float*)(a.ws + WS_LB);
         for (int e = gt; e < DM; e += NGT) { const float l0 = a.r_lbl[e], l1 = a.r_lbl[DM + e]; lb[e] = 1.0f / (1.0f + expf(l0 - l1)); }
     }
@@ -409,11 +425,16 @@
     }
 }
 
-constexpr int AK_STRIDE = 144, AV_STRIDE = 520, AK_BYTES = 256 * AK_STRIDE, AV_BYTES = 64 * AV_STRIDE;
-__device__ __forceinline__ void p_attention(LAS unsigned char* lds, const bf16_t* QKVZ, const bf16_t* VT, const float* sinks, bf16_t* G0, int G) {
+typedef short v4i16_t __attribute__((ext_vector_type(4)));
+__device__ __forceinline__ u32x2 tr4(const LAS unsigned char* p) { return __builtin_bit_cast(u32x2, __builtin_amdgcn_ds_read_tr16_b64_v4i16((LAS v4i16_t*)p)); }
+__device__ __forceinline__ bf16x8 tr8(const LAS unsigned char* p0, const LAS unsigned char* p1) { const u32x2 a = tr4(p0), b = tr4(p1); return __builtin_bit_cast(bf16x8, (u32x4){a.x, a.y, b.x, b.y}); }
+constexpr int AK_STRIDE = 144, AK_BYTES = 256 * AK_STRIDE, AV_BYTES = AK_BYTES, AO_STRIDE = 272, AO_BYTES = 32 * AO_STRIDE;
+constexpr int ATTN_LDS = AK_BYTES + AV_BYTES + 8 * AO_BYTES;
+__device__ __forceinline__ void p_attention(LAS unsigned char* lds, const bf16_t* QKVZ, const float* sinks, bf16_t* G0, int G) {
     const int tid = threadIdx.x, lane = tid & 63, wid = __builtin_amdgcn_readfirstlane(tid >> 6), r32 = lane & 31, hi = lane >> 5;
-    LAS unsigned char* Ks = lds; LAS unsigned char* Vs = lds + AK_BYTES;
+    LAS unsigned char* Ks = lds; LAS unsigned char* Vs = lds + AK_BYTES; LAS unsigned char* Os = lds + AK_BYTES + AV_BYTES + wid * AO_BYTES;
     const float NEG = -INFINITY;
+    const int orow = lane >> 3, oc8 = (lane & 7) * 8;
     for (int u = blockIdx.x; u < NB * 16 * 2; u += G) {
         const int kvh = u & 1, n = (u >> 1) & 15, b = u >> 5;
         const size_t rowb = (size_t)b * SEQ;
@@ -427,20 +448,30 @@
         }
 #pragma unroll
         for (int i = 0; i < 4; ++i) {
-            const int idx = tid + 512 * i, d = idx >> 5, ch = idx & 31, tok = kstart + ch * 8;
+            const int idx = tid + 512 * i, kr = idx >> 3, ch = idx & 7, tok = kstart + kr;
             u32x4 v = (u32x4){0u, 0u, 0u, 0u};
-            if (tok >= 0) v = *(const u32x4*)(VT + ((size_t)(b * 128 + kvh * 64 + d)) * SEQ + tok);
-            *(LAS u32x2*)(Vs + d * AV_STRIDE + ch * 16) = (u32x2){v.x, v.y};
-            *(LAS u32x2*)(Vs + d * AV_STRIDE + ch * 16 + 8) = (u32x2){v.z, v.w};
-        }
-        __syncthreads();
+            if (tok >= 0) v = *(const u32x4*)(QKVZ + (rowb + tok) * ATTN_IN + 1152 + kvh * 64 + ch * 8);
+            *(LAS u32x4*)(Vs + kr * AK_STRIDE + ch * 16) = v;
+        }
         const int hq = kvh * 8 + wid;
         const float sink2 = sinks[hq] * LOG2E;
+        const size_t row0 = rowb + n * 128;
+        bf16x8 qn[4];
+#pragma unroll
+        for (int d0 = 0; d0 < 4; ++d0) qn[d0] = *(const bf16x8*)(QKVZ + (row0 + r32) * ATTN_IN + hq * 64 + d0 * 16 + hi * 8);
+        __syncthreads();
         for (int j = 0; j < 4; ++j) {
-            const size_t row = rowb + n * 128 + 32 * j + r32;
             bf16x8 qf[4];
 #pragma unroll
-            for (int d0 = 0; d0 < 4; ++d0) qf[d0] = *(const bf16x8*)(QKVZ + row * ATTN_IN + hq * 64 + d0 * 16 + hi * 8);
+            for (int d0 = 0; d0 < 4; ++d0) qf[d0] = qn[d0];
+            {
+                const int jn = (j < 3) ? j + 1 : 3;
+#pragma unroll
+                for (int d0 = 0; d0 < 4; ++d0) qn[d0] = *(const bf16x8*)(QKVZ + (row0 + 32 * jn + r32) * ATTN_IN + hq * 64 + d0 * 16 + hi * 8);
+            }
+            u32x4 zv[4];
+#pragma unroll
+            for (int i = 0; i < 4; ++i) zv[i] = *(const u32x4*)(QKVZ + (row0 + 32 * j + 8 * i + orow) * ATTN_IN + 1280 + hq * 64 + oc8);
             f32x16 st[5];
 #pragma unroll
             for (int tt = 0; tt < 5; ++tt) {
@@ -492,9 +523,8 @@
                         const bf16x8 pf = __builtin_bit_cast(bf16x8, pw);
 #pragma unroll
                         for (int blk = 0; blk < 2; ++blk) {
-                            const LAS unsigned char* vp = Vs + (32 * blk + r32) * AV_STRIDE + (32 * (j + tt) + 16 * ks + 4 * hi) * 2;
-                            const u32x2 lo = *(const LAS u32x2*)vp, hh = *(const LAS u32x2*)(vp + 16);
-                            const bf16x8 vf = __builtin_bit_cast(bf16x8, (u32x4){lo.x, lo.y, hh.x, hh.y});
+                            const LAS unsigned char* vp = Vs + (32 * (j + tt) + 16 * ks + 4 * hi + ((lane & 15) >> 2)) * AK_STRIDE + (32 * blk + 16 * ((lane >> 4) & 1) + 4 * (lane & 3)) * 2;
+                            const bf16x8 vf = tr8(vp, vp + 8 * AK_STRIDE);
                             ot[blk] = __builtin_amdgcn_mfma_f32_32x32x16_bf16(vf, pf, ot[blk], 0, 0, 0);
                         }
                     }
@@ -503,13 +533,19 @@
 #pragma unroll
             for (int blk = 0; blk < 2; ++blk)
 #pragma unroll
-                for (int rq = 0; rq < 4; ++rq) {
-                    const int d = 32 * blk + 8 * rq + 4 * hi;
-                    const u32x2 z = *(const u32x2*)(QKVZ + row * ATTN_IN + 1280 + hq * 64 + d);
-                    const float o0 = ot[blk][4 * rq + 0] * inv * bf_lo(z.x), o1 = ot[blk][4 * rq + 1] * inv * bf_hi(z.x);
-                    const float o2 = ot[blk][4 * rq + 2] * inv * bf_lo(z.y), o3 = ot[blk][4 * rq + 3] * inv * bf_hi(z.y);
-                    *(u32x2*)(G0 + row * DM + hq * 64 + d) = (u32x2){cvtpk(o0, o1), cvtpk(o2, o3)};
-                }
+                for (int rq = 0; rq < 4; ++rq)
+                    *(LAS f32x4*)(Os + r32 * AO_STRIDE + (32 * blk + 8 * rq + 4 * hi) * 4) = (f32x4){ot[blk][4 * rq + 0] * inv, ot[blk][4 * rq + 1] * inv, ot[blk][4 * rq + 2] * inv, ot[blk][4 * rq + 3] * inv};
+            asm volatile("s_waitcnt lgkmcnt(0)" ::: "memory");
+#pragma unroll
+            for (int i = 0; i < 4; ++i) {
+                const LAS unsigned char* op = Os + (8 * i + orow) * AO_STRIDE + oc8 * 4;
+                const f32x4 a = *(const LAS f32x4*)op, c = *(const LAS f32x4*)(op + 16);
+                u32x4 w; const u32x4 z = zv[i];
+                w.x = cvtpk(a[0] * bf_lo(z.x), a[1] * bf_hi(z.x)); w.y = cvtpk(a[2] * bf_lo(z.y), a[3] * bf_hi(z.y));
+                w.z = cvtpk(c[0] * bf_lo(z.z), c[1] * bf_hi(z.z)); w.w = cvtpk(c[2] * bf_lo(z.w), c[3] * bf_hi(z.w));
+                *(u32x4*)(G0 + (row0 + 32 * j + 8 * i + orow) * DM + hq * 64 + oc8) = w;
+            }
+            asm volatile("s_waitcnt lgkmcnt(0)" ::: "memory");
         }
         __syncthreads();
     }
@@ -519,9 +555,6 @@
 constexpr int R_QD = 0, R_QR = R_QD + RC * RQ_STRIDE, R_KR = R_QR + RC * RQ_STRIDE, R_KD = R_KR + RC * RQ_STRIDE, R_V = R_KD + RC * RQ_STRIDE, R_PS = R_V + RC * RQ_STRIDE,
               R_DEC = R_PS + 8 * 128 * 4, R_O = R_DEC + 512, R_END = R_O + RC * R_OSTRIDE;
 #define LDS_BAR() do { asm volatile("s_waitcnt lgkmcnt(0)" ::: "memory"); __builtin_amdgcn_s_barrier(); asm volatile("" ::: "memory"); } while (0)
-typedef short v4i16_t __attribute__((ext_vector_type(4)));
-__device__ __forceinline__ u32x2 tr4(const LAS unsigned char* p) { return __builtin_bit_cast(u32x2, __builtin_amdgcn_ds_read_tr16_b64_v4i16((LAS v4i16_t*)p)); }
-__device__ __forceinline__ bf16x8 tr8(const LAS unsigned char* p0, const LAS unsigned char* p1) { const u32x2 a = tr4(p0), b = tr4(p1); return __builtin_bit_cast(bf16x8, (u32x4){a.x, a.y, b.x, b.y}); }
 struct RecRegs { unsigned q[4], g[4], v[4]; u32x4 z; };
 __device__ __forceinline__ void rec_load(RecRegs& R, const bf16_t* REC, size_t crow, int wid, int lane, int tid) {
 #pragma unroll
@@ -723,12 +756,13 @@
     __syncthreads();
 }
 
-constexpr int MISC_OFF = 131072 + 320;
+constexpr int MISC_OFF = 147456 - 64;
 constexpr int LDS_BYTES = 147456;
-static_assert(pg8::STAGE_BYTES <= LDS_BYTES && AK_BYTES + AV_BYTES <= LDS_BYTES && R_END <= LDS_BYTES, "LDS map");
+static_assert(pg8::STAGE_BYTES <= LDS_BYTES && ATTN_LDS <= MISC_OFF && R_END <= LDS_BYTES, "LDS map");
 constexpr int N_PHASES = 9;
 #define PROBE_LO -1
 #define PROBE_HI 6
+#define PROBE_NULL 0
 
 __global__ void __launch_bounds__(512, 2) hybrid_fwd(Args a) {
     extern __shared__ __attribute__((aligned(16))) unsigned char lds_raw[];
@@ -749,15 +783,21 @@
     XcdBarrier xbar = xcd_barrier_post(barw, misc);
     if (IN(1)) {
         pg8::Gemm g{(const bf16_t*)(ws + WS_H), (const bf16_t*)(ws + WS_WIN0), MTOK, ATTN_IN, DM}; pg8::StaticOrder S; S.init(MTOK, ATTN_IN, G, (int)blockIdx.x);
-        pg8::EpiAttnIn E{(bf16_t*)(ws + WS_QKVZ), (bf16_t*)(ws + WS_VT), a.a_bin, (const float*)(ws + WS_ROPE)};
+        pg8::EpiAttnIn E{(bf16_t*)(ws + WS_QKVZ), (const float*)(ws + WS_BIASP), (const unsigned*)(ws + WS_ROPE)};
+#if PROBE_NULL
+        if (a.flags) { pg8::EpiNull EN{(float*)(ws + WS_PART)}; pg8::gemm_phase<pg8::EpiNull, true, true>(lds, g, S, EN); } else
+#endif
         pg8::gemm_phase<pg8::EpiAttnIn, true, true>(lds, g, S, E);
     }
     SEAM(1);
-    if (IN(2)) p_attention(lds, (const bf16_t*)(ws + WS_QKVZ), (const bf16_t*)(ws + WS_VT), a.a_sinks, (bf16_t*)(ws + WS_G0), G);
+    if (IN(2)) p_attention(lds, (const bf16_t*)(ws + WS_QKVZ), a.a_sinks, (bf16_t*)(ws + WS_G0), G);
     SEAM(2);
     if (IN(3)) {
         pg8::Gemm g{(const bf16_t*)(ws + WS_G0), (const bf16_t*)(ws + WS_WOUT0), MTOK, DM, DM}; pg8::StaticOrder S; S.init(MTOK, DM, G, (int)blockIdx.x);
         pg8::EpiOut E{(bf16_t*)(ws + WS_Y), a.a_bout, (float*)(ws + WS_PART)};
+#if PROBE_NULL
+        if (a.flags) { pg8::EpiNull EN{(float*)(ws + WS_PART)}; pg8::gemm_phase<pg8::EpiNull, true, true>(lds, g, S, EN); } else
+#endif
         pg8::gemm_phase<pg8::EpiOut, true, true>(lds, g, S, E);
     }
     SEAM(3);
@@ -766,6 +806,9 @@
     if (IN(5)) {
         pg8::Gemm g{(const bf16_t*)(ws + WS_H), (const bf16_t*)(ws + WS_WIN1), MTOK, REC_IN, DM}; pg8::StaticOrder S; S.init(MTOK, REC_IN, G, (int)blockIdx.x);
         pg8::EpiRecIn E{(bf16_t*)(ws + WS_BIG), (const float*)(ws + WS_LB)};
+#if PROBE_NULL
+        if (a.flags) { pg8::EpiRecInT<true> EN{(bf16_t*)(ws + WS_BIG), (const float*)(ws + WS_LB)}; pg8::gemm_phase<pg8::EpiRecInT<true>, true, true>(lds, g, S, EN); } else
+#endif
         pg8::gemm_phase<pg8::EpiRecIn, true, true>(lds, g, S, E);
     }
     SEAM(5);
@@ -801,8 +844,16 @@
     a.out = (float*)d_out; a.ws = (unsigned char*)d_ws;
     void* args[] = {&a};
 #if PROBE_LO >= 0
+#if PROBE_NULL
+    a.ph_lo = 0; a.ph_hi = PROBE_LO;
+    if (PROBE_LO > 0) (void)hipLaunchCooperativeKernel((const void*)hybrid_fwd, dim3(grid), dim3(512), args, LDS_BYTES, stream);
+    a.ph_lo = PROBE_LO; a.ph_hi = PROBE_HI; a.flags = 1;
+    (void)hipLaunchCooperativeKernel((const void*)hybrid_fwd, dim3(grid), dim3(512), args, LDS_BYTES, stream);
+    a.flags = 0;
+#else
     a.ph_lo = 0; a.ph_hi = PROBE_HI;
     (void)hipLaunchCooperativeKernel((const void*)hybrid_fwd, dim3(grid), dim3(512), args, LDS_BYTES, stream);
+#endif
     a.ph_lo = PROBE_LO; a.ph_hi = N_PHASES;
 #else
     a.ph_lo = 0; a.ph_hi = N_PHASES;
```

After: 1.728 ms. 1.06x faster.
